# Kernel tuning notes

Measured on AMD Instinct MI355X. Metric: run time of the kernel, lower is better.

## Reference

```python
import math
import jax
import jax.numpy as jnp
from jax import lax
import numpy as np


D_MODEL = 2048
BATCH = 2
SEQ = 4096
DEPTH = 4

GRID_W = 64
CTX_LEN = 256
N_EVEN = (DEPTH + 1) // 2
N_ODD = DEPTH // 2
EPS = 1e-6

GLA_HEADS = 4
GLA_DK = 128
GLA_DV = 256
GLA_GATE_RANK = 16
GLA_TAU = 16.0
GLA_CHUNK = 64
SC_WIDTH = 1024
DA_HEADS = 8
DA_DQK = 64
DA_DV = 128
ROPE_BASE = 10000.0
ROPE_PAIRS = DA_DQK // 4
Q_BLOCK = 128
ML_HEADS = 4
ML_DK = 128
ML_DV = 256
ML_CHUNK = 64
D_FF = 5632

EVEN_SIZES = (GLA_HEADS * GLA_DK, GLA_HEADS * GLA_DK, GLA_HEADS * GLA_DV, GLA_HEADS * GLA_DV,
              2 * GLA_GATE_RANK, SC_WIDTH, SC_WIDTH, SC_WIDTH)
ODD_SIZES = (DA_HEADS * 2 * DA_DQK, DA_HEADS * 2 * DA_DQK, DA_HEADS * DA_DV,
             ML_HEADS * ML_DK, ML_HEADS * ML_DK, ML_HEADS * ML_DV, ML_HEADS * ML_DV, 4 * ML_HEADS)
EVEN_IN = sum(EVEN_SIZES)
ODD_IN = sum(ODD_SIZES)
EVEN_MIX = GLA_HEADS * GLA_DV + SC_WIDTH
ODD_MIX = DA_HEADS * DA_DV + ML_HEADS * ML_DV


def _rmsnorm(x, g):
    xf = x.astype(jnp.float32)
    y = xf * lax.rsqrt(jnp.mean(xf * xf, axis=-1, keepdims=True) + EPS)
    return (y * g.astype(jnp.float32)).astype(x.dtype)


def _dwconv3(x, w):
    xp = jnp.pad(x, ((0, 0), (1, 1), (0, 0)))
    return xp[:, :-2] * w[0] + xp[:, 1:-1] * w[1] + xp[:, 2:] * w[2]


def _split(a, sizes):
    idx = [int(i) for i in np.cumsum(sizes)[:-1]]
    return jnp.split(a, idx, axis=-1)


def _to_heads(a, h):
    b, n, _ = a.shape
    return a.reshape(b, n, h, -1).transpose(0, 2, 1, 3)


def _from_heads(a):
    b, h, n, d = a.shape
    return a.transpose(0, 2, 1, 3).reshape(b, n, h * d)


def _to_chunks(a, size):
    n = a.shape[2]
    a = a.reshape(a.shape[:2] + (n // size, size) + a.shape[3:])
    return jnp.moveaxis(a, 2, 0).astype(jnp.float32)


def _from_chunks(o):
    o = jnp.moveaxis(o, 0, 2)
    return o.reshape(o.shape[:2] + (-1, o.shape[-1]))


def _gla_scan(q, k, v, g, s0):
    L = GLA_CHUNK
    mask = jnp.tril(jnp.ones((L, L), dtype=bool))[:, :, None]

    def step(S, inp):
        qc, kc, vc, gc = inp
        b = jnp.cumsum(gc, axis=2)
        o_inter = jnp.einsum('bhld,bhde->bhle', qc * jnp.exp(b), S)
        rel = jnp.where(mask, b[:, :, :, None, :] - b[:, :, None, :, :], -jnp.inf)
        A = jnp.einsum('bhijd,bhjd->bhij', qc[:, :, :, None, :] * jnp.exp(rel), kc)
        o_intra = jnp.einsum('bhij,bhje->bhie', A, vc)
        b_last = b[:, :, -1:, :]
        S_new = jnp.exp(b_last[:, :, 0, :])[..., None] * S + jnp.einsum(
            'bhld,bhle->bhde', kc * jnp.exp(b_last - b), vc)
        return S_new, o_inter + o_intra

    S, o = lax.scan(step, s0, tuple(_to_chunks(a, L) for a in (q, k, v, g)))
    return _from_chunks(o), S


def _mlstm_scan(q, k, v, ig, fg, state):
    L = ML_CHUNK
    mask = jnp.tril(jnp.ones((L, L), dtype=bool))

    def step(carry, inp):
        C, n, m = carry
        qc, kc, vc, ic, fc = inp
        b = jnp.cumsum(jax.nn.log_sigmoid(fc), axis=-1)
        a = b + m[..., None]
        dmat = jnp.where(mask, b[..., :, None] - b[..., None, :] + ic[..., None, :], -jnp.inf)
        m_t = jnp.maximum(a, jnp.max(dmat, axis=-1))
        w_inter = jnp.exp(a - m_t)
        s = jnp.einsum('bhtd,bhsd->bhts', qc, kc) * jnp.exp(dmat - m_t[..., None])
        num = w_inter[..., None] * jnp.einsum('bhtd,bhde->bhte', qc, C) + jnp.einsum('bhts,bhse->bhte', s, vc)
        den = w_inter * jnp.einsum('bhtd,bhd->bht', qc, n) + jnp.sum(s, axis=-1)
        h = num / jnp.maximum(jnp.abs(den), jnp.exp(-m_t))[..., None]
        b_last = b[..., -1]
        g_s = b_last[..., None] - b + ic
        m_new = jnp.maximum(b_last + m, jnp.max(g_s, axis=-1))
        carry_decay = jnp.exp(b_last + m - m_new)
        w_s = jnp.exp(g_s - m_new[..., None])
        C_new = carry_decay[..., None, None] * C + jnp.einsum('bhs,bhsd,bhse->bhde', w_s, kc, vc)
        n_new = carry_decay[..., None] * n + jnp.einsum('bhs,bhsd->bhd', w_s, kc)
        return (C_new, n_new, m_new), h

    state, h = lax.scan(step, state, tuple(_to_chunks(a, L) for a in (q, k, v, ig, fg)))
    return _from_chunks(h), state


def _bidir_prefix_scan(scan_fn, init, ctx_fwd, lat_fwd, ctx_bwd, lat_bwd):
    flip = lambda t: tuple(jnp.flip(a, axis=2) for a in t)
    oc_f, st_f = scan_fn(*ctx_fwd, init)
    ol_f, _ = scan_fn(*lat_fwd, st_f)
    oc_b, st_b = scan_fn(*flip(ctx_bwd), init)
    ol_b, _ = scan_fn(*flip(lat_bwd), st_b)
    return oc_f + jnp.flip(oc_b, axis=2), ol_f + jnp.flip(ol_b, axis=2)


def _axial_rope_tables(n_lat):
    rows = n_lat // GRID_W
    row = jnp.repeat(jnp.arange(rows, dtype=jnp.float32), GRID_W)
    col = jnp.tile(jnp.arange(GRID_W, dtype=jnp.float32), rows)
    inv = jnp.power(ROPE_BASE, -jnp.arange(ROPE_PAIRS, dtype=jnp.float32) / ROPE_PAIRS)
    ang_r = row[:, None] * inv
    ang_c = col[:, None] * inv
    return (jnp.cos(ang_r), jnp.sin(ang_r), jnp.cos(ang_c), jnp.sin(ang_c))


def _rope_half(x, cos, sin):
    x1, x2 = jnp.split(x, 2, axis=-1)
    return jnp.concatenate([x1 * cos - x2 * sin, x1 * sin + x2 * cos], axis=-1)


def _axial_rope(x, tabs):
    cr, sr, cc, sc = (t[None, :, None, None, :] for t in tabs)
    xr, xc = jnp.split(x, 2, axis=-1)
    return jnp.concatenate([_rope_half(xr, cr, sr), _rope_half(xc, cc, sc)], axis=-1).astype(x.dtype)


def _diff_softmax(q, k, v, lam):
    s = jnp.einsum('bqhmd,bkhmd->bhmqk', q, k).astype(jnp.float32) * (DA_DQK ** -0.5)
    p = jax.nn.softmax(s, axis=-1)
    w = p[:, :, 0] - lam * p[:, :, 1]
    return jnp.einsum('bhqk,bkhe->bqhe', w.astype(v.dtype), v)


def _even_mixer(hc, hl, w_in, w_out, gate_w2, gate_b, gla_norm_g, sc_conv_w):
    def project(h):
        q, k, v, r, glr, sx, sb, scg = _split(h @ w_in, EVEN_SIZES)
        glr_f, glr_b = jnp.split(glr, 2, axis=-1)
        g_f = jax.nn.log_sigmoid(glr_f @ gate_w2[0] + gate_b[0]) / GLA_TAU
        g_b = jax.nn.log_sigmoid(glr_b @ gate_w2[1] + gate_b[1]) / GLA_TAU
        qkv = (_to_heads(q, GLA_HEADS) * (GLA_DK ** -0.5), _to_heads(k, GLA_HEADS), _to_heads(v, GLA_HEADS))
        conv_out = sb * _dwconv3(scg * sx, sc_conv_w)
        return qkv + (_to_heads(g_f, GLA_HEADS),), qkv + (_to_heads(g_b, GLA_HEADS),), r, conv_out

    fc, bc, rc, cc = project(hc)
    fl, bl, rl, cl = project(hl)
    bsz = hl.shape[0]
    init = jnp.zeros((bsz, GLA_HEADS, GLA_DK, GLA_DV), jnp.float32)
    oc, ol = _bidir_prefix_scan(_gla_scan, init, fc, fl, bc, bl)

    def finish(o, r, conv_out):
        o = _from_heads(_rmsnorm(o.astype(r.dtype), gla_norm_g)) * jax.nn.silu(r)
        return jnp.concatenate([o, conv_out], axis=-1) @ w_out

    return finish(oc, rc, cc), finish(ol, rl, cl)


def _odd_mixer(hc, hl, rope_tabs, layer, w_in, w_out, qn_g, kn_g, lam_p, subln_g,
               ml_conv_w, ml_gate_b, ml_norm_g):
    lam_init = 0.8 - 0.6 * math.exp(-0.3 * layer)
    lam = (jnp.exp(jnp.sum(lam_p[0] * lam_p[1]).astype(jnp.float32))
           - jnp.exp(jnp.sum(lam_p[2] * lam_p[3]).astype(jnp.float32)) + lam_init)

    def project(h, tabs):
        bsz, n, _ = h.shape
        dq, dk, dv, mq, mk, mv, mo, mg = _split(h @ w_in, ODD_SIZES)
        q = _rmsnorm(dq.reshape(bsz, n, DA_HEADS, 2, DA_DQK), qn_g)
        k = _rmsnorm(dk.reshape(bsz, n, DA_HEADS, 2, DA_DQK), kn_g)
        if tabs is not None:
            q = _axial_rope(q, tabs)
            k = _axial_rope(k, tabs)
        v = dv.reshape(bsz, n, DA_HEADS, DA_DV)
        mqk = jax.nn.silu(_dwconv3(jnp.concatenate([mq, mk], axis=-1), ml_conv_w))
        mq, mk = jnp.split(mqk, 2, axis=-1)
        gates = (mg + ml_gate_b).reshape(bsz, n, 2, 2, ML_HEADS)
        gates = jnp.moveaxis(gates, 1, -1).astype(jnp.float32)
        hq, hk, hv = _to_heads(mq, ML_HEADS), _to_heads(mk, ML_HEADS) * (ML_DK ** -0.5), _to_heads(mv, ML_HEADS)
        fwd = (hq, hk, hv, gates[:, 0, 0], gates[:, 0, 1])
        bwd = (hq, hk, hv, gates[:, 1, 0], gates[:, 1, 1])
        return (q, k, v), fwd, bwd, mo

    (qc, kc, vc), fc, bc, moc = project(hc, None)
    (ql, kl, vl), fl, bl, mol = project(hl, rope_tabs)

    da_c = _diff_softmax(qc, kc, vc, lam)
    bsz, n_lat = ql.shape[:2]
    k_all = jnp.concatenate([kc, kl], axis=1)
    v_all = jnp.concatenate([vc, vl], axis=1)
    qb = jnp.moveaxis(ql.reshape((bsz, n_lat // Q_BLOCK, Q_BLOCK) + ql.shape[2:]), 1, 0)
    da_l = lax.map(lambda qq: _diff_softmax(qq, k_all, v_all, lam), qb)
    da_l = jnp.moveaxis(da_l, 0, 1).reshape(bsz, n_lat, DA_HEADS, DA_DV)

    init = (jnp.zeros((bsz, ML_HEADS, ML_DK, ML_DV), jnp.float32),
            jnp.zeros((bsz, ML_HEADS, ML_DK), jnp.float32),
            jnp.zeros((bsz, ML_HEADS), jnp.float32))
    mc, ml = _bidir_prefix_scan(_mlstm_scan, init, fc, fl, bc, bl)

    def finish(da, m, mo):
        b_, n_ = da.shape[:2]
        da = (_rmsnorm(da, subln_g) * (1.0 - lam_init)).reshape(b_, n_, DA_HEADS * DA_DV)
        m = _from_heads(_rmsnorm(m.astype(mo.dtype), ml_norm_g)) * jax.nn.sigmoid(mo)
        return jnp.concatenate([da, m], axis=-1) @ w_out

    return finish(da_c, mc, moc), finish(da_l, ml, mol)


def _conv_ffn(h, w_up, conv_w, conv_b, w_down):
    gate, val = jnp.split(h @ w_up, 2, axis=-1)
    return (jax.nn.silu(_dwconv3(gate, conv_w) + conv_b) * val) @ w_down


def setup_inputs(seed: int = 0) -> dict:
    key = jax.random.key(seed)
    ks = iter(jax.random.split(key, 40))
    f32 = jnp.float32
    D = D_MODEL
    nrm = lambda shape, scale: scale * jax.random.normal(next(ks), shape, f32)
    gain = lambda shape: 1.0 + 0.02 * jax.random.normal(next(ks), shape, f32)
    ib = 0.1 * jax.random.normal(next(ks), (N_ODD, 2, 1, ML_HEADS), f32)
    fb = jax.random.uniform(next(ks), (N_ODD, 2, 1, ML_HEADS), f32, 3.0, 6.0)
    return {
        'x': nrm((BATCH, SEQ, D), 1.0),
        'c': nrm((BATCH, D), 1.0),
        'ctx': nrm((BATCH, CTX_LEN, D), 1.0),
        'c_ctx': nrm((D,), 1.0),
        'ada_w': nrm((DEPTH, D, 6 * D), 0.3 * D ** -0.5),
        'ada_b': nrm((DEPTH, 6 * D), 0.02),
        'norm1_g': gain((DEPTH, D)),
        'norm2_g': gain((DEPTH, D)),
        'ev_w_in': nrm((N_EVEN, D, EVEN_IN), D ** -0.5),
        'ev_w_out': nrm((N_EVEN, EVEN_MIX, D), EVEN_MIX ** -0.5),
        'gla_gate_w2': nrm((N_EVEN, 2, GLA_GATE_RANK, GLA_HEADS * GLA_DK), GLA_GATE_RANK ** -0.5),
        'gla_gate_b': nrm((N_EVEN, 2, GLA_HEADS * GLA_DK), 0.1),
        'gla_norm_g': gain((N_EVEN, GLA_DV)),
        'sc_conv_w': nrm((N_EVEN, 3, SC_WIDTH), 3 ** -0.5),
        'od_w_in': nrm((N_ODD, D, ODD_IN), D ** -0.5),
        'od_w_out': nrm((N_ODD, ODD_MIX, D), ODD_MIX ** -0.5),
        'da_qnorm_g': gain((N_ODD, DA_DQK)),
        'da_knorm_g': gain((N_ODD, DA_DQK)),
        'da_lambda': nrm((N_ODD, 4, DA_DQK), 0.1),
        'da_subln_g': gain((N_ODD, DA_DV)),
        'ml_conv_w': nrm((N_ODD, 3, 2 * ML_HEADS * ML_DK), 3 ** -0.5),
        'ml_gate_b': jnp.concatenate([ib, fb], axis=2).reshape(N_ODD, 4 * ML_HEADS),
        'ml_norm_g': gain((N_ODD, ML_DV)),
        'ffn_w_up': nrm((DEPTH, D, 2 * D_FF), D ** -0.5),
        'ffn_conv_w': nrm((DEPTH, 3, D_FF), 3 ** -0.5),
        'ffn_conv_b': nrm((DEPTH, D_FF), 0.02),
        'ffn_w_down': nrm((DEPTH, D_FF, D), D_FF ** -0.5),
    }


def reference(x, c, ctx, c_ctx, ada_w, ada_b, norm1_g, norm2_g, ev_w_in, ev_w_out, gla_gate_w2,
              gla_gate_b, gla_norm_g, sc_conv_w, od_w_in, od_w_out, da_qnorm_g, da_knorm_g, da_lambda,
              da_subln_g, ml_conv_w, ml_gate_b, ml_norm_g, ffn_w_up, ffn_conv_w, ffn_conv_b, ffn_w_down):
    n_lat = x.shape[1]
    rope_tabs = _axial_rope_tables(n_lat)
    xl, xc = x, ctx
    for layer in range(DEPTH):
        last = layer == DEPTH - 1
        mod_l = (jax.nn.silu(c) @ ada_w[layer] + ada_b[layer])[:, None, :]
        mod_c = (jax.nn.silu(c_ctx) @ ada_w[layer] + ada_b[layer])[None, None, :]
        sh1_l, sc1_l, g1_l, sh2_l, sc2_l, g2_l = jnp.split(mod_l, 6, axis=-1)
        sh1_c, sc1_c, g1_c, sh2_c, sc2_c, g2_c = jnp.split(mod_c, 6, axis=-1)

        hl = _rmsnorm(xl, norm1_g[layer]) * (1.0 + sc1_l) + sh1_l
        hc = _rmsnorm(xc, norm1_g[layer]) * (1.0 + sc1_c) + sh1_c
        if layer % 2 == 0:
            i = layer // 2
            oc, ol = _even_mixer(hc, hl, ev_w_in[i], ev_w_out[i], gla_gate_w2[i], gla_gate_b[i],
                                 gla_norm_g[i], sc_conv_w[i])
        else:
            i = layer // 2
            oc, ol = _odd_mixer(hc, hl, rope_tabs, layer, od_w_in[i], od_w_out[i], da_qnorm_g[i],
                                da_knorm_g[i], da_lambda[i], da_subln_g[i], ml_conv_w[i],
                                ml_gate_b[i], ml_norm_g[i])
        xl = xl + g1_l * ol
        hl = _rmsnorm(xl, norm2_g[layer]) * (1.0 + sc2_l) + sh2_l
        xl = xl + g2_l * _conv_ffn(hl, ffn_w_up[layer], ffn_conv_w[layer], ffn_conv_b[layer], ffn_w_down[layer])
        if not last:
            xc = xc + g1_c * oc
            hc = _rmsnorm(xc, norm2_g[layer]) * (1.0 + sc2_c) + sh2_c
            xc = xc + g2_c * _conv_ffn(hc, ffn_w_up[layer], ffn_conv_w[layer], ffn_conv_b[layer], ffn_w_down[layer])
    return xl
```

## Files before the change

kernel.hip:

```cpp
#include <hip/hip_runtime.h>
#include <cstdio>
#include <cstdint>
namespace pg8 {
#define PG8_LAS __attribute__((address_space(3)))
typedef unsigned short bf16_t;
typedef short bf16x8 __attribute__((ext_vector_type(8)));
typedef float f32x4 __attribute__((ext_vector_type(4)));
typedef unsigned u32x4 __attribute__((ext_vector_type(4)));
constexpr int BM = 256, BK = 64, HALF = 128, HTB = HALF * BK * 2  , STAGE_BYTES = 8 * HTB, NXCD = 8, WGM = 8;

__host__ __device__ __forceinline__ int lds_byte(int r, int c) { const int st = (r >> 4) * 2 + (c >> 5), rr = r & 15, cc = c & 31, ob = rr * 64 + cc * 2; return st * 1024 + (ob ^ (((ob >> 9) & 1) << 5)); }
__host__ __device__ __forceinline__ void stage_rc(int b, int& R, int& C) { const int st = b / 1024, sb = b % 1024, swz = sb ^ (((sb >> 9) & 1) << 5); R = (st >> 1) * 16 + swz / 64; C = (st & 1) * 32 + (swz % 64) / 2; }
__host__ __device__ __forceinline__ int perm32(int rho) { const int n = rho >> 4, i = rho & 15; return 8 * (i >> 2) + 4 * n + (i & 3); }

struct Unit { int pm, pn; };
struct Gemm { const bf16_t* A; const bf16_t* Bt; int M, N, K; };

struct StaticOrder {
    int nM, nN, nwg, G, c;
    __host__ __device__ void init(int M, int N, int G_, int c_) { nM = M / BM; nN = N / BM; nwg = nM * nN; G = G_; c = c_; }
    __host__ __device__ bool next(int i, Unit& u) const {
        const long L = (long)i * G + c; if (L >= nwg) return false;
        int wgid = (int)L; { const int q = nwg / NXCD, r = nwg % NXCD, xcd = wgid % NXCD, off = wgid / NXCD; wgid = (xcd < r ? xcd * (q + 1) : r * (q + 1) + (xcd - r) * q) + off; }
        const int nig = WGM * nN, gid = wgid / nig, fm = gid * WGM, gsz = (nM - fm) < WGM ? (nM - fm) : WGM;
        u.pm = fm + ((wgid % nig) % gsz); u.pn = (wgid % nig) / gsz; return true;
    }
    __device__ __forceinline__ void a_ready(const Unit&) const {}
    __device__ __forceinline__ void done(const Unit&) const {}
};
__device__ __forceinline__ unsigned cvt_pk_bf16(float lo, float hi) { unsigned r; asm volatile("v_cvt_pk_bf16_f32 %0, %1, %2" : "=v"(r) : "v"(lo), "v"(hi)); return r; }

struct EpiStore {
    static constexpr bool PERM = true, AFTER_DRAIN = false;
    bf16_t* O; int ldc;
    __device__ __forceinline__ void operator()(const f32x4 (&acc)[2][2][4][2], const Unit& u, int wr, int wc, int fr, int fq) const {
        const int row0 = u.pm * BM + wr * 64 + fr, col0 = u.pn * BM + wc * 32 + 8 * fq;
#pragma unroll
        for (int ai = 0; ai < 2; ++ai)
#pragma unroll
            for (int m = 0; m < 4; ++m) { bf16_t* rowp = O + (size_t)(row0 + ai * HALF + m * 16) * ldc + col0;
#pragma unroll
                for (int bj = 0; bj < 2; ++bj) { const f32x4 v0 = acc[ai][bj][m][0], v1 = acc[ai][bj][m][1];
                    u32x4 w; w.x = cvt_pk_bf16(v0[0], v0[1]); w.y = cvt_pk_bf16(v0[2], v0[3]); w.z = cvt_pk_bf16(v1[0], v1[1]); w.w = cvt_pk_bf16(v1[2], v1[3]);
                    *(u32x4*)(rowp + bj * HALF) = w; } }
    }
};
struct EpiResid {
    static constexpr bool PERM = false, AFTER_DRAIN = false;
    float* X; const float* gate; float* out; int final_; int dry;
    __device__ __forceinline__ void operator()(const f32x4 (&acc)[2][2][4][2], const Unit& u, int wr, int wc, int fr, int fq) const {
        if (final_ && u.pm >= 32) return;
        const int mi = u.pm < 32 ? (u.pm >> 4) : 2;
        const float* g = gate + (size_t)mi * 12288;
        const int row0 = u.pm * BM + wr * 64 + fr, col0 = u.pn * BM + wc * 32 + 4 * fq;
        f32x4 gv[2][2];
#pragma unroll
        for (int bj = 0; bj < 2; ++bj)
#pragma unroll
            for (int n = 0; n < 2; ++n) gv[bj][n] = *(const f32x4*)(g + col0 + bj * HALF + n * 16);
        if (dry && gv[0][0][0] != 1.2345e30f) return;
#pragma unroll
        for (int ai = 0; ai < 2; ++ai)
#pragma unroll
            for (int m = 0; m < 4; ++m) { const size_t ro = (size_t)(row0 + ai * HALF + m * 16) * 2048 + col0; const float* xr = X + ro; float* orow = (final_ ? out : X) + ro;
#pragma unroll
                for (int bj = 0; bj < 2; ++bj)
#pragma unroll
                    for (int n = 0; n < 2; ++n) { const f32x4 xv = *(const f32x4*)(xr + bj * HALF + n * 16); *(f32x4*)(orow + bj * HALF + n * 16) = xv + gv[bj][n] * acc[ai][bj][m][n]; } }
    }
};
template <class Epi, class Sched, bool ALIGN_EPI = false, bool SP2 = false>
__device__ __forceinline__ void gemm_phase(PG8_LAS unsigned char* lds, const Gemm g, const Sched& S, const Epi& E) {
    int tid = threadIdx.x; asm volatile("" : "+v"(tid));
    const int wid = __builtin_amdgcn_readfirstlane(tid >> 6), lane = tid & 63, wr = wid >> 2, wc = wid & 3, fr = lane & 15, fq = lane >> 4;
    const int K = g.K, nt = K / BK;
    unsigned voffA[2], voffB[2];
#pragma unroll
    for (int i = 0; i < 2; ++i) { int R, C; stage_rc(tid * 16 + i * 8192, R, C); const int Rb = Epi::PERM ? ((R & ~31) + perm32(R & 31)) : R;
        voffA[i] = (unsigned)(R * K + C) * 2u; voffB[i] = (unsigned)(Rb * K + C) * 2u; }
    const size_t kstep = (size_t)(BK * 2);
    const size_t hstep = (size_t)HALF * K * 2;
    const size_t tstep = 2 * hstep;
    const unsigned ldsw = (unsigned)wid * 1024u;
    const int aoff = lds_byte(wr * 64 + fr, fq * 8), boff = lds_byte(wc * 32 + fr, fq * 8);
#define PG8_SA(b, h) (((b) * 2 + (h)) * HTB)
#define PG8_SB(b, h) ((4 + (b) * 2 + (h)) * HTB)
#define PG8_STAGE(bufoff, gbase, voff) do { _Pragma("unroll") for (int _i = 0; _i < 2; ++_i) \
        __builtin_amdgcn_global_load_lds((const unsigned*)((const char*)(gbase) + (voff)[_i]), (PG8_LAS unsigned*)(lds + (bufoff) + ldsw + _i * 8192), 16, 0, 0); } while (0)
#define PG8_LDA(dst, b, h) do { _Pragma("unroll") for (int m = 0; m < 4; ++m) _Pragma("unroll") for (int k = 0; k < 2; ++k) dst[m][k] = *(const PG8_LAS bf16x8*)(lds + PG8_SA(b, h) + aoff + m * 2048 + k * 1024); } while (0)
#define PG8_LDB(dst, b, h) do { _Pragma("unroll") for (int n = 0; n < 2; ++n) _Pragma("unroll") for (int k = 0; k < 2; ++k) dst[n][k] = *(const PG8_LAS bf16x8*)(lds + PG8_SB(b, h) + boff + n * 2048 + k * 1024); } while (0)
#define PG8_MMA(ai, bj, At, Bt) do { __builtin_amdgcn_s_setprio(1); _Pragma("unroll") for (int m = 0; m < 4; ++m) _Pragma("unroll") for (int n = 0; n < 2; ++n) _Pragma("unroll") for (int k = 0; k < 2; ++k) \
        acc[ai][bj][m][n] = __builtin_amdgcn_mfma_f32_16x16x32_bf16(Bt[n][k], At[m][k], acc[ai][bj][m][n], 0, 0, 0); __builtin_amdgcn_s_setprio(0); } while (0)
#define PG8_WAIT_V(n) asm volatile("s_waitcnt vmcnt(" #n ")" ::: "memory")
#define PG8_WAIT_L(n) asm volatile("s_waitcnt lgkmcnt(" #n ")" ::: "memory")
#define PG8_BAR __builtin_amdgcn_s_barrier()
#define PG8_SCHED __builtin_amdgcn_sched_barrier(0)
    Unit cur, nxt; int ui = 0;
    if (!S.next(0, cur)) return;
    f32x4 acc[2][2][4][2];
#pragma unroll
    for (int a = 0; a < 2; ++a)
#pragma unroll
        for (int b = 0; b < 2; ++b)
#pragma unroll
            for (int m = 0; m < 4; ++m)
#pragma unroll
                for (int n = 0; n < 2; ++n) acc[a][b][m][n] = (f32x4){0.f, 0.f, 0.f, 0.f};
    bf16x8 At[4][2], B0[2][2], B1[2][2];
    const char* cA = (const char*)g.A + (size_t)cur.pm * tstep; const char* cB = (const char*)g.Bt + (size_t)cur.pn * tstep;
    S.a_ready(cur);
    if constexpr (SP2) {
        PG8_STAGE(PG8_SB(0, 0), cB, voffB); PG8_STAGE(PG8_SB(0, 1), cB + hstep, voffB); PG8_STAGE(PG8_SA(0, 0), cA, voffA); PG8_STAGE(PG8_SA(0, 1), cA + hstep, voffA);
        if (wr == 1) PG8_BAR;
        PG8_WAIT_V(2); PG8_BAR;
        PG8_STAGE(PG8_SB(1, 0), cB + kstep, voffB); PG8_STAGE(PG8_SA(1, 0), cA + kstep, voffA); PG8_STAGE(PG8_SB(1, 1), cB + hstep + kstep, voffB);
        PG8_WAIT_V(6); PG8_BAR;
    } else {
        PG8_STAGE(PG8_SB(0, 0), cB, voffB); PG8_STAGE(PG8_SA(0, 0), cA, voffA); PG8_STAGE(PG8_SB(0, 1), cB + hstep, voffB); PG8_STAGE(PG8_SA(0, 1), cA + hstep, voffA);
        if (wr == 1) PG8_BAR;
        PG8_WAIT_V(4); PG8_BAR;
        PG8_STAGE(PG8_SB(1, 0), cB + kstep, voffB); PG8_STAGE(PG8_SA(1, 0), cA + kstep, voffA); PG8_STAGE(PG8_SB(1, 1), cB + hstep + kstep, voffB);
        PG8_WAIT_V(6); PG8_BAR;
    }
    for (;;) {
        const bool has_next = S.next(ui + 1, nxt);
        const char* nA = has_next ? (const char*)g.A + (size_t)nxt.pm * tstep : cA; const char* nB = has_next ? (const char*)g.Bt + (size_t)nxt.pn * tstep : cB;
        for (int t = 0; t < nt; t += 2) {
            const bool last = (t == nt - 2);
            const char* a1 = cA + (size_t)(t + 1) * kstep;
            const char* a2 = last ? nA : cA + (size_t)(t + 2) * kstep; const char* b2 = last ? nB : cB + (size_t)(t + 2) * kstep;
            const char* a3 = a2 + kstep; const char* b3 = b2 + kstep;
            if (last && has_next) S.a_ready(nxt);
            if constexpr (SP2) {
            PG8_LDB(B0, 0, 0); PG8_LDB(B1, 0, 1); PG8_SCHED; PG8_LDA(At, 0, 0); PG8_STAGE(PG8_SA(1, 1), a1 + hstep, voffA);
            PG8_WAIT_V(8); PG8_WAIT_L(0); PG8_BAR; PG8_MMA(0, 0, At, B0); PG8_MMA(0, 1, At, B1); PG8_BAR; PG8_SCHED;
            PG8_LDA(At, 0, 1); PG8_STAGE(PG8_SB(0, 0), b2, voffB); PG8_STAGE(PG8_SB(0, 1), b2 + hstep, voffB); PG8_STAGE(PG8_SA(0, 0), a2, voffA);
            PG8_WAIT_V(8); PG8_WAIT_L(0); PG8_BAR; PG8_MMA(1, 0, At, B0); PG8_MMA(1, 1, At, B1); PG8_BAR; PG8_SCHED;
            PG8_LDB(B0, 1, 0); PG8_LDB(B1, 1, 1); PG8_SCHED; PG8_LDA(At, 1, 0); PG8_STAGE(PG8_SA(0, 1), a2 + hstep, voffA);
            PG8_WAIT_V(8); PG8_WAIT_L(0); PG8_BAR; PG8_MMA(0, 0, At, B0); PG8_MMA(0, 1, At, B1); PG8_BAR; PG8_SCHED;
            PG8_LDA(At, 1, 1); PG8_STAGE(PG8_SB(1, 0), b3, voffB); PG8_STAGE(PG8_SB(1, 1), b3 + hstep, voffB); PG8_STAGE(PG8_SA(1, 0), a3, voffA);
            PG8_WAIT_V(8); PG8_WAIT_L(0); PG8_BAR; PG8_MMA(1, 0, At, B0); PG8_MMA(1, 1, At, B1); PG8_BAR; PG8_SCHED;
            } else {
            PG8_LDB(B0, 0, 0); PG8_SCHED; PG8_LDA(At, 0, 0); PG8_STAGE(PG8_SA(1, 1), a1 + hstep, voffA);
            PG8_WAIT_L(8); PG8_BAR; PG8_WAIT_L(0); PG8_MMA(0, 0, At, B0); PG8_BAR; PG8_SCHED;
            PG8_LDB(B1, 0, 1); PG8_STAGE(PG8_SB(0, 0), b2, voffB);
            PG8_BAR; PG8_WAIT_L(0); PG8_MMA(0, 1, At, B1); PG8_BAR;
            PG8_LDA(At, 0, 1); PG8_STAGE(PG8_SA(0, 0), a2, voffA);
            PG8_BAR; PG8_WAIT_L(0); PG8_MMA(1, 0, At, B0); PG8_BAR; PG8_SCHED;
            PG8_STAGE(PG8_SB(0, 1), b2 + hstep, voffB);
            PG8_WAIT_V(6); PG8_BAR; PG8_MMA(1, 1, At, B1); PG8_BAR;
            PG8_LDB(B0, 1, 0); PG8_SCHED; PG8_LDA(At, 1, 0); PG8_STAGE(PG8_SA(0, 1), a2 + hstep, voffA);
            PG8_WAIT_L(8); PG8_BAR; PG8_WAIT_L(0); PG8_MMA(0, 0, At, B0); PG8_BAR; PG8_SCHED;
            PG8_LDB(B1, 1, 1); PG8_STAGE(PG8_SB(1, 0), b3, voffB);
            PG8_BAR; PG8_WAIT_L(0); PG8_MMA(0, 1, At, B1); PG8_BAR;
            PG8_LDA(At, 1, 1); PG8_STAGE(PG8_SA(1, 0), a3, voffA);
            PG8_BAR; PG8_WAIT_L(0); PG8_MMA(1, 0, At, B0); PG8_BAR; PG8_SCHED;
            PG8_STAGE(PG8_SB(1, 1), b3 + hstep, voffB);
            PG8_WAIT_V(6); PG8_BAR; PG8_MMA(1, 1, At, B1); PG8_BAR;
            }
        }
        if constexpr (ALIGN_EPI) { if (wr == 0) PG8_BAR; }
        if constexpr (!Epi::AFTER_DRAIN) { E(acc, cur, wr, wc, fr, fq); S.done(cur); }
        if (!has_next) break;
#pragma unroll
        for (int a = 0; a < 2; ++a)
#pragma unroll
            for (int b = 0; b < 2; ++b)
#pragma unroll
                for (int m = 0; m < 4; ++m)
#pragma unroll
                    for (int n = 0; n < 2; ++n) acc[a][b][m][n] = (f32x4){0.f, 0.f, 0.f, 0.f};
        cur = nxt; cA = nA; cB = nB; ++ui;
        if constexpr (ALIGN_EPI) { if (wr == 1) PG8_BAR; }
    }
    PG8_WAIT_V(0);
    if constexpr (!ALIGN_EPI) { if (wr == 0) PG8_BAR; }
    PG8_BAR;
    if constexpr (Epi::AFTER_DRAIN) { E.fused(acc, cur, wr, wc, fr, fq, lds, wid, lane); S.done(cur); }
#undef PG8_SA
#undef PG8_SB
#undef PG8_STAGE
#undef PG8_LDA
#undef PG8_LDB
#undef PG8_MMA
#undef PG8_WAIT_V
#undef PG8_WAIT_L
#undef PG8_BAR
#undef PG8_SCHED
}
}
#define GAS __attribute__((address_space(1)))
#define LAS __attribute__((address_space(3)))
typedef unsigned short bf16;
typedef unsigned v4u __attribute__((ext_vector_type(4)));
typedef unsigned v2u __attribute__((ext_vector_type(2)));
typedef float f32x4 __attribute__((ext_vector_type(4)));
typedef float f32x16 __attribute__((ext_vector_type(16)));
typedef short bf16x8 __attribute__((ext_vector_type(8)));
typedef short s16x4 __attribute__((ext_vector_type(4)));
typedef GAS unsigned gu32;
#define RLX_AGENT __ATOMIC_RELAXED, __HIP_MEMORY_SCOPE_AGENT
#define XB_TMO      128
#define XB_XCNT(j)  (256  + 64 * (j))
#define XB_XSUB(j)  (1280 + 64 * (j))
#define XB_XGEN(j)  (2304 + 64 * (j))
#define XB_TOP      3328
#define XB_TOPGEN   3392
#define XCD_BAR_WORDS 3456
#define XB_SPIN_CAP (1u << 18)

__device__ __forceinline__ unsigned xb_ld(unsigned* p)              { return __hip_atomic_load(p, __ATOMIC_RELAXED, __HIP_MEMORY_SCOPE_AGENT); }
__device__ __forceinline__ unsigned xb_add(unsigned* p, unsigned v) { return __hip_atomic_fetch_add(p, v, __ATOMIC_RELAXED, __HIP_MEMORY_SCOPE_AGENT); }
__device__ __forceinline__ unsigned xb_xcc_id() { return (unsigned)__builtin_amdgcn_s_getreg((3 << 11) | 20) & 0xFu; }
#define XB_SPIN(cond, bar) do { unsigned _sp = 0; while (cond) { __builtin_amdgcn_s_sleep(1); \
    if ((++_sp & 255u) == 0u) { if (xb_ld(&(bar)[XB_TMO])) break; if (_sp > XB_SPIN_CAP) { atomicAdd(&(bar)[XB_TMO], 1u); break; } } } } while (0)

struct XcdBarrier {
    unsigned* bar; unsigned x;
    volatile LAS unsigned* st;
};

__device__ __forceinline__ XcdBarrier xcd_barrier_post(unsigned* bar, volatile LAS unsigned* st) {
    XcdBarrier b; b.bar = bar; b.x = xb_xcc_id(); b.st = st;
    if (threadIdx.x == 0) (void)xb_add(&bar[XB_XCNT(b.x)], 1u);
    return b;
}
__device__ __forceinline__ void xcd_barrier_complete(unsigned* bar, unsigned x, unsigned& nloc, unsigned& nx) {
    const unsigned G = gridDim.x * gridDim.y * gridDim.z;
    unsigned sum, cnt, mine, sp = 0u;
    for (;;) {
        sum = 0u; cnt = 0u; mine = 0u;
#pragma unroll
        for (unsigned j = 0; j < 16; ++j) { const unsigned c = xb_ld(&bar[XB_XCNT(j)]); sum += c; cnt += (c > 0u) ? 1u : 0u; mine = (j == x) ? c : mine; }
        if (sum == G) break;
        __builtin_amdgcn_s_sleep(1);
        if ((++sp & 255u) == 0u) { if (xb_ld(&bar[XB_TMO])) break; if (sp > XB_SPIN_CAP) { atomicAdd(&bar[XB_TMO], 1u); break; } }
    }
    nloc = mine > 0u ? mine : 1u; nx = cnt > 0u ? cnt : 1u;
}

__device__ __forceinline__ void xcd_barrier(const XcdBarrier& b) {
    asm volatile("s_waitcnt vmcnt(0)" ::: "memory");
    __syncthreads();
    if (threadIdx.x == 0) {
        unsigned* bar = b.bar;
        __builtin_amdgcn_s_waitcnt(0);
        unsigned nloc = b.st[0], nx = b.st[1];
        if (nloc == 0u) { xcd_barrier_complete(bar, b.x, nloc, nx); b.st[0] = nloc; b.st[1] = nx; }
        const unsigned old = xb_add(&bar[XB_XSUB(b.x)], 1u);
        const unsigned gen = old / nloc;
        if (old + 1u == (gen + 1u) * nloc) {
            __builtin_amdgcn_fence(__ATOMIC_RELEASE, "agent");
            asm volatile("s_waitcnt vmcnt(0)" ::: "memory");
            const unsigned og = xb_add(&bar[XB_TOP], 1u);
            const unsigned tg = og / nx;
            if (og + 1u == (tg + 1u) * nx) xb_add(&bar[XB_TOPGEN], 1u);
            else XB_SPIN(xb_ld(&bar[XB_TOPGEN]) == tg, bar);
            __builtin_amdgcn_fence(__ATOMIC_ACQUIRE, "agent");
            xb_add(&bar[XB_XGEN(b.x)], 1u);
            asm volatile("s_waitcnt vmcnt(0)" ::: "memory");
        } else {
            XB_SPIN(xb_ld(&bar[XB_XGEN(b.x)]) == gen, bar);
            __builtin_amdgcn_fence(__ATOMIC_ACQUIRE, "agent");
            asm volatile("s_waitcnt vmcnt(0)" ::: "memory");
        }
    }
    __syncthreads();
}
#ifndef ONE_LAUNCH
#define ONE_LAUNCH 1
#endif
#ifndef NLAYERS
#define NLAYERS 4
#endif
constexpr int DM = 2048, MR = 8704, NLATR = 8192;
constexpr int NINP = 6400, DFF = 5632, NUP = 11264, EVIN = 6176, ODIN = 6160;
constexpr int NWAVES = 8, NTHR = 512;
constexpr float EPS = 1e-6f;
constexpr int NCHUNK = 68;
constexpr int PPL = 11, NPH = 1 + 4 * PPL;
constexpr size_t MiB = 1ull << 20;
constexpr size_t WS_CTL = 0, CTL_BYTES = 1 * MiB;
constexpr size_t WS_MOD = 1 * MiB, WS_ROPE = 1 * MiB + 640 * 1024;
constexpr size_t WS_W = 4 * MiB, W_LAYER = 99 * MiB, W_OUT = 25 * MiB, W_UP = 33 * MiB, W_DN = 77 * MiB;
constexpr size_t WS_XS = 400 * MiB, WS_H = 468 * MiB, WS_MIX = 502 * MiB, WS_P = 536 * MiB, WS_U = 644 * MiB, WS_ACT = 832 * MiB;
constexpr size_t WS_QR = 926 * MiB, WS_KR = 943 * MiB, WS_MQK = 960 * MiB, WS_DST = 977 * MiB, WS_SST = 1113 * MiB, WS_SM = 1181 * MiB, WS_END = 1186 * MiB;
constexpr size_t SM_GAM = 0, SM_DN = 1 * MiB, SM_NIN = 2 * MiB, SM_BL = 3 * MiB, SM_ML = 3 * MiB + 8192, SM_MIN = 3 * MiB + 16384;
constexpr int CW_BAR = 4096;
constexpr int LDS_BYTES = 147456, MISC_OFF = 131072 + 320;

struct Args { const float* in[27]; float* out; unsigned char* ws; int ph_lo, ph_hi, li, pad; };

__device__ __forceinline__ float bf_lo(unsigned u) { return __builtin_bit_cast(float, u << 16); }
__device__ __forceinline__ float bf_hi(unsigned u) { return __builtin_bit_cast(float, u & 0xffff0000u); }
__device__ __forceinline__ float bf1(bf16 b) { return __builtin_bit_cast(float, (unsigned)b << 16); }
typedef float f32x2_t __attribute__((ext_vector_type(2))); typedef __bf16 bf16x2_t __attribute__((ext_vector_type(2)));
__device__ __forceinline__ unsigned pk2(float lo, float hi) { f32x2_t v = {lo, hi}; bf16x2_t b = __builtin_convertvector(v, bf16x2_t); return __builtin_bit_cast(unsigned, b); }
__device__ __forceinline__ bf16 f2bf(float f) { return (bf16)(pk2(f, 0.f) & 0xffffu); }
__device__ __forceinline__ void unpack8(const v4u w, float (&f)[8]) { f[0] = bf_lo(w.x); f[1] = bf_hi(w.x); f[2] = bf_lo(w.y); f[3] = bf_hi(w.y); f[4] = bf_lo(w.z); f[5] = bf_hi(w.z); f[6] = bf_lo(w.w); f[7] = bf_hi(w.w); }
__device__ __forceinline__ v4u pack8(const float (&f)[8]) { v4u w; w.x = pk2(f[0], f[1]); w.y = pk2(f[2], f[3]); w.z = pk2(f[4], f[5]); w.w = pk2(f[6], f[7]); return w; }
__device__ __forceinline__ float silu_f(float x) { return x / (1.f + __expf(-x)); }
__device__ __forceinline__ float sigmoid_f(float x) { return 1.f / (1.f + __expf(-x)); }
__device__ __forceinline__ float logsig_f(float z) { return fminf(z, 0.f) - log1pf(__expf(-fabsf(z))); }
__device__ __forceinline__ float wave_sum(float v) {
#pragma unroll
    for (int o = 1; o < 64; o <<= 1) v += __shfl_xor(v, o);
    return v;
}
__device__ __forceinline__ float wave_max(float v) {
#pragma unroll
    for (int o = 1; o < 64; o <<= 1) v = fmaxf(v, __shfl_xor(v, o));
    return v;
}
__device__ __forceinline__ float wave_scan_sum(float v, int dir, int lane) {
#pragma unroll
    for (int o = 1; o < 64; o <<= 1) { const float up = __shfl_up(v, o), dn = __shfl_down(v, o); if (dir == 0) { if (lane >= o) v += up; } else { if (lane + o < 64) v += dn; } }
    return v;
}
__device__ __forceinline__ float wave_scan_max(float v, int dir, int lane) {
#pragma unroll
    for (int o = 1; o < 64; o <<= 1) { const float up = __shfl_up(v, o), dn = __shfl_down(v, o); if (dir == 0) { if (lane >= o) v = fmaxf(v, up); } else { if (lane + o < 64) v = fmaxf(v, dn); } }
    return v;
}
__device__ __forceinline__ bool seq_start(int r) { return r < NLATR ? (r & 4095) == 0 : ((r - NLATR) & 255) == 0; }

__device__ __forceinline__ bf16x8 frag_row(LAS const unsigned char* base, int stride, int row0, int k0, int lane) {
    return *(LAS const bf16x8*)(base + (row0 + (lane & 31)) * stride + (k0 + 8 * (lane >> 5)) * 2);
}
__device__ __forceinline__ s16x4 tr4(LAS const unsigned char* p) { return __builtin_amdgcn_ds_read_tr16_b64_v4i16((LAS s16x4*)p); }
__device__ __forceinline__ bf16x8 frag_tr(LAS const unsigned char* base, int stride, int k0, int col0, int lane) {
    const int h = lane >> 5, blk = (lane >> 4) & 1, q = (lane & 15) >> 2, p = lane & 3;
    LAS const unsigned char* a = base + (k0 + 8 * h + q) * stride + (col0 + 16 * blk + 4 * p) * 2;
    const s16x4 lo = tr4(a), hi = tr4(a + 4 * stride);
    return (bf16x8){lo[0], lo[1], lo[2], lo[3], hi[0], hi[1], hi[2], hi[3]};
}
__device__ __forceinline__ bf16x8 frag_tr_perm(LAS const unsigned char* base, int stride, int k0, int col0, int lane) {
    const int h = lane >> 5, blk = (lane >> 4) & 1, q = (lane & 15) >> 2, p = lane & 3;
    LAS const unsigned char* a = base + (k0 + 4 * h + q) * stride + (col0 + 16 * blk + 4 * p) * 2;
    const s16x4 lo = tr4(a), hi = tr4(a + 8 * stride);
    return (bf16x8){lo[0], lo[1], lo[2], lo[3], hi[0], hi[1], hi[2], hi[3]};
}
#define MFMA32(a, b, c) __builtin_amdgcn_mfma_f32_32x32x16_bf16((a), (b), (c), 0, 0, 0)
__device__ __forceinline__ f32x16 zero16() { f32x16 z;
#pragma unroll
    for (int i = 0; i < 16; ++i) z[i] = 0.f;
    return z; }
__device__ __forceinline__ void load_tile(LAS unsigned char* dst, int ls, const bf16* src, size_t ld, int rows, int cols, int tid) {
    const int cpr = cols >> 3, n = rows * cpr;
    for (int c = tid; c < n; c += NTHR) { const int r = c / cpr, cc = c - r * cpr; *(LAS v4u*)(dst + r * ls + cc * 16) = *(const v4u*)(src + (size_t)r * ld + cc * 8); }
}

struct TrItem { const float* W; bf16* WT; int K, N, k0, n0; };
__device__ __forceinline__ void tr_issue(const TrItem& t, f32x4 (&v)[8], int lane) {
    const int n = t.n0 + 4 * (lane & 7);
#pragma unroll
    for (int i = 0; i < 8; ++i) { const int kk = 8 * i + (lane >> 3); v[i] = n < t.N ? *(const f32x4*)(t.W + (size_t)(t.k0 + kk) * t.N + n) : (f32x4){0.f, 0.f, 0.f, 0.f}; }
}
__device__ __forceinline__ void tr_finish(const TrItem& t, const f32x4 (&v)[8], LAS float* scr, int lane) {
#pragma unroll
    for (int i = 0; i < 8; ++i) { const int kk = 8 * i + (lane >> 3); LAS float* d = scr + kk * 33 + 4 * (lane & 7); d[0] = v[i].x; d[1] = v[i].y; d[2] = v[i].z; d[3] = v[i].w; }
    asm volatile("s_waitcnt lgkmcnt(0)" ::: "memory");
    const int c = lane & 7;
#pragma unroll
    for (int j = 0; j < 4; ++j) { const int nn = (lane >> 3) + 8 * j; const LAS float* s = scr + (8 * c) * 33 + nn;
        v4u o; o.x = pk2(s[0 * 33], s[1 * 33]); o.y = pk2(s[2 * 33], s[3 * 33]); o.z = pk2(s[4 * 33], s[5 * 33]); o.w = pk2(s[6 * 33], s[7 * 33]);
        *(v4u*)(t.WT + (size_t)(t.n0 + nn) * t.K + t.k0 + 8 * c) = o; }
    asm volatile("s_waitcnt lgkmcnt(0)" ::: "memory");
}
__device__ __forceinline__ void tr_decode(const Args& a, unsigned char* ws, int g, TrItem& t) {
    const int layer = g / 25344; int r = g - layer * 25344; const int li = layer >> 1;
    unsigned char* wb = ws + WS_W + (size_t)layer * W_LAYER;
    int nblk;
    if (r < 6400) { if (layer & 1) { t.W = a.in[14] + (size_t)li * DM * ODIN; t.N = ODIN; } else { t.W = a.in[8] + (size_t)li * DM * EVIN; t.N = EVIN; } t.WT = (bf16*)wb; t.K = DM; nblk = NINP / 32; }
    else if ((r -= 6400) < 2048) { t.W = (layer & 1 ? a.in[15] : a.in[9]) + (size_t)li * DM * DM; t.N = DM; t.WT = (bf16*)(wb + W_OUT); t.K = DM; nblk = DM / 32; }
    else if ((r -= 2048) < 11264) { t.W = a.in[23] + (size_t)layer * DM * NUP; t.N = NUP; t.WT = (bf16*)(wb + W_UP); t.K = DM; nblk = NUP / 32; }
    else { r -= 11264; t.W = a.in[26] + (size_t)layer * DFF * DM; t.N = DM; t.WT = (bf16*)(wb + W_DN); t.K = DFF; nblk = DM / 32; }
    const int kb = r / nblk, nb = r - kb * nblk; t.k0 = 64 * kb; t.n0 = 32 * nb;
}
__device__ __forceinline__ void ph_prologue(const Args& a, unsigned char* ws, LAS unsigned char* lds, int tid, int lane, int wave, int bid, int G) {
    float* MOD = (float*)(ws + WS_MOD);
    LAS float* vec = (LAS float*)(lds + 73728);
    LAS float* red = (LAS float*)(lds + 98304);
    for (int e = tid; e < 3 * DM; e += NTHR) { const float v = e < 2 * DM ? a.in[1][e] : a.in[3][e - 2 * DM]; vec[e] = silu_f(v); }
    __syncthreads();
    for (int it = bid; it < 4 * 192; it += G) {
        const int layer = it / 192, cg = it - layer * 192, col = cg * 64 + 4 * (lane & 15), rq = lane >> 4;
        const float* W = a.in[4] + (size_t)layer * DM * 12288 + col;
        f32x4 a0 = {0.f, 0.f, 0.f, 0.f}, a1 = a0, a2 = a0;
#pragma unroll 16
        for (int i = 0; i < 64; ++i) { const int kk = 256 * wave + 4 * i + rq; const f32x4 w4 = *(const f32x4*)(W + (size_t)kk * 12288);
            a0 += w4 * vec[kk]; a1 += w4 * vec[DM + kk]; a2 += w4 * vec[2 * DM + kk]; }
#pragma unroll
        for (int e = 0; e < 4; ++e) { a0[e] += __shfl_xor(a0[e], 16); a0[e] += __shfl_xor(a0[e], 32); a1[e] += __shfl_xor(a1[e], 16); a1[e] += __shfl_xor(a1[e], 32); a2[e] += __shfl_xor(a2[e], 16); a2[e] += __shfl_xor(a2[e], 32); }
        if (lane < 16) { *(LAS f32x4*)(red + (wave * 3 + 0) * 64 + 4 * lane) = a0; *(LAS f32x4*)(red + (wave * 3 + 1) * 64 + 4 * lane) = a1; *(LAS f32x4*)(red + (wave * 3 + 2) * 64 + 4 * lane) = a2; }
        __syncthreads();
        if (tid < 192) { const int j = tid >> 6, c = tid & 63; float s = a.in[5][layer * 12288 + cg * 64 + c];
#pragma unroll
            for (int w = 0; w < 8; ++w) s += red[(w * 3 + j) * 64 + c];
            MOD[(size_t)(layer * 3 + j) * 12288 + cg * 64 + c] = s; }
        __syncthreads();
    }
    if (bid == G - 1) { float* rope = (float*)(ws + WS_ROPE);
        for (int e = tid; e < 1024; e += NTHR) { const int pos = e >> 4, f = e & 15; const float inv = powf(10000.f, -(float)f / 16.f), ang = (float)pos * inv; rope[e] = cosf(ang); rope[1024 + e] = sinf(ang); } }
    { f32x4* XS = (f32x4*)(ws + WS_XS); const f32x4* x4 = (const f32x4*)a.in[0]; const f32x4* c4 = (const f32x4*)a.in[2];
      const int nl = NLATR * DM / 4, nt = MR * DM / 4, NTt = G * NTHR;
      for (int e = bid * NTHR + tid; e < nt; e += 2 * NTt) { const int e1 = e + NTt; const f32x4 v0 = e < nl ? x4[e] : c4[e - nl]; f32x4 v1 = v0; if (e1 < nt) v1 = e1 < nl ? x4[e1] : c4[e1 - nl]; XS[e] = v0; if (e1 < nt) XS[e1] = v1; } }
    LAS float* scr = (LAS float*)(lds + wave * 8448);
    const int gw = bid * NWAVES + wave, NGW = G * NWAVES;
    constexpr int NITEMS = 4 * 25344;
    TrItem cur, nxt; f32x4 va[8], vb[8];
    int g = gw;
    if (g < NITEMS) { tr_decode(a, ws, g, cur); tr_issue(cur, va, lane); }
    while (g < NITEMS) {
        const int g1 = g + NGW; if (g1 < NITEMS) { tr_decode(a, ws, g1, nxt); tr_issue(nxt, vb, lane); }
        tr_finish(cur, va, scr, lane);
        const int g2 = g1 + NGW; if (g1 < NITEMS) { if (g2 < NITEMS) { tr_decode(a, ws, g2, cur); tr_issue(cur, va, lane); } tr_finish(nxt, vb, scr, lane); }
        g = g2;
    }
}

__device__ __forceinline__ void ph_norm(const float* XS, const float* ng, const float* msh, const float* msc, bf16* H, int gw, int NGW, int lane) {
    for (int row = gw; row < MR; row += NGW) {
        const int mi = row < NLATR ? (row >> 12) : 2;
        const f32x4* xr = (const f32x4*)(XS + (size_t)row * DM) + lane;
        f32x4 v[8]; float ss = 0.f;
#pragma unroll
        for (int j = 0; j < 8; ++j) { v[j] = xr[64 * j]; ss += (v[j].x * v[j].x + v[j].y * v[j].y) + (v[j].z * v[j].z + v[j].w * v[j].w); }
        const float r = rsqrtf(wave_sum(ss) * (1.f / DM) + EPS);
#pragma unroll
        for (int j = 0; j < 8; ++j) { const int col = 4 * lane + 256 * j;
            const f32x4 g4 = *(const f32x4*)(ng + col), sc4 = *(const f32x4*)(msc + (size_t)mi * 12288 + col), sh4 = *(const f32x4*)(msh + (size_t)mi * 12288 + col);
            const f32x4 y = v[j] * r * g4 * (sc4 + 1.f) + sh4;
            v2u o; o.x = pk2(y.x, y.y); o.y = pk2(y.z, y.w);
            *(v2u*)(H + (size_t)row * DM + col) = o; }
    }
}

template <int MODE>
__device__ __forceinline__ void ph_conv(const bf16* SRC, const float* cw, const float* cb, bf16* DST, int gtid, int NT) {
    constexpr int NC = MODE == 0 ? DFF : 1024, NCG = NC / 8, NRB = MR / 16;
    constexpr int LDS_ = MODE == 0 ? NUP : NINP, LDD = MODE == 0 ? DFF : (MODE == 1 ? DM : 1024);
    for (int it = gtid; it < NRB * NCG; it += NT) {
        const int rb = it / NCG, cg = it - rb * NCG, r0 = rb * 16, c0 = cg * 8;
        float w0[8], w1[8], w2[8], bb[8];
#pragma unroll
        for (int j = 0; j < 8; ++j) { w0[j] = cw[c0 + j]; w1[j] = cw[NC + c0 + j]; w2[j] = cw[2 * NC + c0 + j]; bb[j] = MODE == 0 ? cb[c0 + j] : 0.f; }
        auto ld = [&](int r, float (&f)[8]) {
            if (MODE == 0) { unpack8(*(const v4u*)(SRC + (size_t)r * LDS_ + c0), f); }
            else if (MODE == 1) { float s1[8], s2[8]; unpack8(*(const v4u*)(SRC + (size_t)r * LDS_ + 3104 + c0), s1); unpack8(*(const v4u*)(SRC + (size_t)r * LDS_ + 5152 + c0), s2);
#pragma unroll
                for (int j = 0; j < 8; ++j) f[j] = s1[j] * s2[j]; }
            else { unpack8(*(const v4u*)(SRC + (size_t)r * LDS_ + 3072 + c0), f); }
        };
        float prev[8], cur[8], nxt[8];
        if (!seq_start(r0)) ld(r0 - 1, prev); else {
#pragma unroll
            for (int j = 0; j < 8; ++j) prev[j] = 0.f; }
        ld(r0, cur);
#pragma unroll 2
        for (int i = 0; i < 16; ++i) {
            const int r = r0 + i;
            if (i < 15 || !seq_start(r0 + 16)) ld(r + 1, nxt); else {
#pragma unroll
                for (int j = 0; j < 8; ++j) nxt[j] = 0.f; }
            float o[8];
            if (MODE == 0) { float vv[8]; unpack8(*(const v4u*)(SRC + (size_t)r * LDS_ + DFF + c0), vv);
#pragma unroll
                for (int j = 0; j < 8; ++j) o[j] = silu_f(w0[j] * prev[j] + w1[j] * cur[j] + w2[j] * nxt[j] + bb[j]) * vv[j]; }
            else if (MODE == 1) { float vv[8]; unpack8(*(const v4u*)(SRC + (size_t)r * LDS_ + 4128 + c0), vv);
#pragma unroll
                for (int j = 0; j < 8; ++j) o[j] = (w0[j] * prev[j] + w1[j] * cur[j] + w2[j] * nxt[j]) * vv[j]; }
            else { const float sc = c0 >= 512 ? 0.08838834764831845f : 1.f;
#pragma unroll
                for (int j = 0; j < 8; ++j) o[j] = silu_f(w0[j] * prev[j] + w1[j] * cur[j] + w2[j] * nxt[j]) * sc; }
            *(v4u*)(DST + (size_t)r * LDD + (MODE == 1 ? 1024 : 0) + c0) = pack8(o);
#pragma unroll
            for (int j = 0; j < 8; ++j) { prev[j] = cur[j]; cur[j] = nxt[j]; }
        }
    }
}

__device__ __forceinline__ void ph_qkprep(const bf16* P, const float* qg, const float* kg, const float* rope, bf16* QR, bf16* KR, int gw, int NGW, int lane) {
    for (int it = gw; it < MR * 4; it += NGW) {
        const int row = it >> 2, qtr = it & 3, isk = qtr >> 1;
        float x[8]; unpack8(*(const v4u*)(P + (size_t)row * NINP + isk * 1024 + (qtr & 1) * 512 + 8 * lane), x);
        float ss = 0.f;
#pragma unroll
        for (int j = 0; j < 8; ++j) ss += x[j] * x[j];
        ss += __shfl_xor(ss, 1); ss += __shfl_xor(ss, 2); ss += __shfl_xor(ss, 4);
        const float r = rsqrtf(ss * (1.f / 64.f) + EPS);
        const int i = lane & 7; const float* gp = (isk ? kg : qg) + 8 * i;
        float y[8], o[8];
#pragma unroll
        for (int j = 0; j < 8; ++j) y[j] = x[j] * r * gp[j];
        if (row < NLATR) {
            const int t = row & 4095, pos = (i < 4) ? (t >> 6) : (t & 63), f0 = 8 * (i & 1);
#pragma unroll
            for (int j = 0; j < 8; ++j) { const float pj = __shfl_xor(y[j], 2), c = rope[pos * 16 + f0 + j], s = rope[1024 + pos * 16 + f0 + j];
                o[j] = (i & 2) ? (pj * s + y[j] * c) : (y[j] * c - pj * s); }
        } else {
#pragma unroll
            for (int j = 0; j < 8; ++j) o[j] = y[j]; }
        if (!isk) {
#pragma unroll
            for (int j = 0; j < 8; ++j) o[j] *= 0.18033688011112042f; }
        *(v4u*)((isk ? KR : QR) + (size_t)row * 1024 + (qtr & 1) * 512 + 8 * lane) = pack8(o);
    }
}

struct ScanP {
    const bf16* P; const bf16* MQK; bf16* MIX;
    const float* gw2; const float* gb;
    const float* mgb;
    const float* ng;
    float* DSTp; bf16* SSTp; float* GAM; float* DN; float* NIN; float* BL; float* ML; float* MINp;
};
__device__ __forceinline__ void scan_unit(int u, int& b, int& head, int& mm, int& rowbase) {
    b = u / 272; const int rem = u - b * 272; head = rem / 68; mm = rem - head * 68;
    rowbase = mm < 4 ? NLATR + b * 256 + 64 * mm : b * 4096 + 64 * (mm - 4);
}
__device__ __forceinline__ int scan_chunk(int mm, int dir) { return dir ? (mm < 4 ? 3 - mm : 71 - mm) : mm; }

__device__ __forceinline__ void gla_gates(const ScanP& s, LAS const float* glr, LAS float* tot, int head, int dir, int tid, float (&bb)[16], float& btot) {
    const int dk = tid & 127, grp = tid >> 7;
    float w2[16];
#pragma unroll
    for (int r = 0; r < 16; ++r) w2[r] = s.gw2[(dir * 16 + r) * 512 + head * 128 + dk];
    const float bias = s.gb[dir * 512 + head * 128 + dk];
#pragma unroll
    for (int tt = 0; tt < 16; ++tt) { const int t = 16 * grp + tt; float z = bias;
#pragma unroll
        for (int r = 0; r < 16; ++r) z += glr[t * 32 + dir * 16 + r] * w2[r];
        bb[tt] = logsig_f(z) * 0.0625f; }
    if (dir == 0) {
#pragma unroll
        for (int tt = 1; tt < 16; ++tt) bb[tt] += bb[tt - 1];
        tot[grp * 128 + dk] = bb[15];
    } else {
#pragma unroll
        for (int tt = 14; tt >= 0; --tt) bb[tt] += bb[tt + 1];
        tot[grp * 128 + dk] = bb[0];
    }
    __syncthreads();
    float off = 0.f; btot = 0.f;
#pragma unroll
    for (int g = 0; g < 4; ++g) { const float tv = tot[g * 128 + dk]; btot += tv; if (dir == 0 ? g < grp : g > grp) off += tv; }
#pragma unroll
    for (int tt = 0; tt < 16; ++tt) bb[tt] += off;
}

template <int MODE>
__device__ __forceinline__ void ph_scan_local(const ScanP& s, LAS unsigned char* lds, int tid, int lane, int wave, int bid, int G) {
    LAS unsigned char* Vs = lds; LAS unsigned char* Kh = lds + 33792;
    LAS float* glr = (LAS float*)(lds + 51200); LAS float* tot = (LAS float*)(lds + 59392); LAS float* wv = (LAS float*)(lds + 61440); LAS float* dnp = (LAS float*)(lds + 61696);
    const int dk = tid & 127, grp = tid >> 7;
    for (int u = bid; u < 544; u += G) {
        int b, head, mm, rowbase; scan_unit(u, b, head, mm, rowbase);
        load_tile(Vs, 528, s.P + (size_t)rowbase * NINP + (MODE ? 4096 : 1024) + head * 256, NINP, 64, 256, tid);
        if (MODE == 0) for (int e = tid; e < 2048; e += NTHR) glr[e] = bf1(s.P[(size_t)(rowbase + (e >> 5)) * NINP + 3072 + (e & 31)]);
        __syncthreads();
        for (int dir = 0; dir < 2; ++dir) {
            const int chain = (b * 4 + head) * 2 + dir, c = scan_chunk(mm, dir); const size_t cc = (size_t)chain * NCHUNK + c;
            if (MODE == 0) {
                float bb[16], btot; gla_gates(s, glr, tot, head, dir, tid, bb, btot);
#pragma unroll
                for (int tt = 0; tt < 16; ++tt) { const int t = 16 * grp + tt; const float kv = bf1(s.P[(size_t)(rowbase + t) * NINP + 512 + head * 128 + dk]) * __expf(btot - bb[tt]);
                    *(LAS bf16*)(Kh + t * 272 + dk * 2) = f2bf(kv); }
                if (grp == 0) s.GAM[cc * 128 + dk] = __expf(btot);
            } else {
                if (wave == 0) {
                    const float ig = bf1(s.P[(size_t)(rowbase + lane) * NINP + 6144 + dir * 8 + head]) + s.mgb[dir * 8 + head];
                    const float fg = bf1(s.P[(size_t)(rowbase + lane) * NINP + 6144 + dir * 8 + 4 + head]) + s.mgb[dir * 8 + 4 + head];
                    const float lf = logsig_f(fg), bcs = wave_scan_sum(lf, dir, lane), blast = wave_sum(lf);
                    const float gs = blast - bcs + ig, mloc = wave_max(gs);
                    wv[lane] = __expf(gs - mloc);
                    if (lane == 0) { s.BL[cc] = blast; s.ML[cc] = mloc; }
                }
                __syncthreads();
                float part = 0.f;
#pragma unroll
                for (int tt = 0; tt < 16; ++tt) { const int t = 16 * grp + tt; const float kv = bf1(s.MQK[(size_t)(rowbase + t) * 1024 + 512 + head * 128 + dk]) * wv[t];
                    *(LAS bf16*)(Kh + t * 272 + dk * 2) = f2bf(kv); part += kv; }
                dnp[grp * 128 + dk] = part;
            }
            __syncthreads();
            if (MODE == 1 && tid < 128) s.DN[cc * 128 + tid] = (dnp[tid] + dnp[128 + tid]) + (dnp[256 + tid] + dnp[384 + tid]);
            f32x16 acc[4];
#pragma unroll
            for (int nt = 0; nt < 4; ++nt) acc[nt] = zero16();
#pragma unroll
            for (int ks = 0; ks < 4; ++ks) { const bf16x8 af = frag_tr(Vs, 528, 16 * ks, 32 * wave, lane);
#pragma unroll
                for (int nt = 0; nt < 4; ++nt) { const bf16x8 bfr = frag_tr(Kh, 272, 16 * ks, 32 * nt, lane); acc[nt] = MFMA32(af, bfr, acc[nt]); } }
            float* D = s.DSTp + cc * 32768;
#pragma unroll
            for (int nt = 0; nt < 4; ++nt)
#pragma unroll
                for (int r = 0; r < 16; ++r) { const int dv = 32 * wave + (r & 3) + 8 * (r >> 2) + 4 * (lane >> 5); D[dv * 128 + 32 * nt + (lane & 31)] = acc[nt][r]; }
            __syncthreads();
        }
    }
}

template <int MODE>
__device__ __forceinline__ void ph_scan_carry(const ScanP& s, int gtid, int NT) {
    for (int e = gtid; e < 16 * 8192; e += NT) {
        const int chain = e >> 13, rem = e & 8191, dv = rem >> 5, dk = (rem & 31) * 4;
        f32x4 st = {0.f, 0.f, 0.f, 0.f}, nst = st; float m = 0.f;
        for (int c0 = 0; c0 < NCHUNK; c0 += 4) {
            f32x4 d[4], gm[4]; float bl[4], ml[4];
#pragma unroll
            for (int j = 0; j < 4; ++j) { const size_t cc = (size_t)chain * NCHUNK + c0 + j; d[j] = *(const f32x4*)(s.DSTp + cc * 32768 + dv * 128 + dk);
                if (MODE == 0) gm[j] = *(const f32x4*)(s.GAM + cc * 128 + dk);
                else { bl[j] = s.BL[cc]; ml[j] = s.ML[cc]; gm[j] = (dv == 0) ? *(const f32x4*)(s.DN + cc * 128 + dk) : (f32x4){0.f, 0.f, 0.f, 0.f}; } }
#pragma unroll
            for (int j = 0; j < 4; ++j) { const size_t cc = (size_t)chain * NCHUNK + c0 + j;
                v2u o; o.x = pk2(st.x, st.y); o.y = pk2(st.z, st.w); *(v2u*)(s.SSTp + cc * 32768 + dv * 128 + dk) = o;
                if (MODE == 0) st = gm[j] * st + d[j];
                else { if (dv == 0) { *(f32x4*)(s.NIN + cc * 128 + dk) = nst; if (dk == 0) s.MINp[cc] = m; }
                    const float mn = fmaxf(bl[j] + m, ml[j]), dec = __expf(bl[j] + m - mn), sc = __expf(ml[j] - mn);
                    st = st * dec + d[j] * sc; nst = nst * dec + gm[j] * sc; m = mn; } }
        }
    }
}

template <int MODE>
__device__ __forceinline__ void ph_scan_out(const ScanP& s, LAS unsigned char* lds, int tid, int lane, int wave, int bid, int G) {
    LAS unsigned char* Vs = lds; LAS unsigned char* Qx = lds + 33792; LAS unsigned char* Ki = lds + 51200; LAS unsigned char* Qi = lds + 68608; LAS unsigned char* Am = lds + 86016;
    LAS float* glr = (LAS float*)(lds + 95232); LAS float* tot = (LAS float*)(lds + 103424);
    LAS float* us = (LAS float*)(lds + 105472); LAS float* Mts = us + 64; LAS float* wint = us + 128; LAS float* thr = us + 192; LAS float* fac = us + 256; LAS float* qn = us + 320; LAS float* rs = us + 384;
    LAS float* qnp = (LAS float*)(lds + 107520);
    LAS float* Os = (LAS float*)lds;
    const int dk = tid & 127, grp = tid >> 7;
    for (int u = bid; u < 544; u += G) {
        int b, head, mm, rowbase; scan_unit(u, b, head, mm, rowbase);
        load_tile(Vs, 528, s.P + (size_t)rowbase * NINP + (MODE ? 4096 : 1024) + head * 256, NINP, 64, 256, tid);
        if (MODE == 0) { for (int e = tid; e < 2048; e += NTHR) glr[e] = bf1(s.P[(size_t)(rowbase + (e >> 5)) * NINP + 3072 + (e & 31)]); if (tid < 64) fac[tid] = 1.f; }
        f32x16 hsum[2]; hsum[0] = zero16(); hsum[1] = zero16();
        __syncthreads();
        for (int dir = 0; dir < 2; ++dir) {
            const int chain = (b * 4 + head) * 2 + dir, c = scan_chunk(mm, dir); const size_t cc = (size_t)chain * NCHUNK + c;
            if (MODE == 0) {
                float bb[16], btot; gla_gates(s, glr, tot, head, dir, tid, bb, btot);
#pragma unroll
                for (int tt = 0; tt < 16; ++tt) { const int t = 16 * grp + tt; const size_t ro = (size_t)(rowbase + t) * NINP + head * 128 + dk;
                    const float qv = bf1(s.P[ro]), kv = bf1(s.P[ro + 512]);
                    *(LAS bf16*)(Qx + t * 272 + dk * 2) = f2bf(qv * __expf(bb[tt]) * 0.08838834764831845f);
                    *(LAS bf16*)(Ki + t * 272 + dk * 2) = f2bf(kv * __expf(-bb[tt])); }
            } else {
                if (wave == 0) {
                    const float ig = bf1(s.P[(size_t)(rowbase + lane) * NINP + 6144 + dir * 8 + head]) + s.mgb[dir * 8 + head];
                    const float fg = bf1(s.P[(size_t)(rowbase + lane) * NINP + 6144 + dir * 8 + 4 + head]) + s.mgb[dir * 8 + 4 + head];
                    const float lf = logsig_f(fg), bcs = wave_scan_sum(lf, dir, lane);
                    const float uu = ig - bcs, pm = wave_scan_max(uu, dir, lane), min_ = s.MINp[cc], Mt = fmaxf(min_, pm);
                    us[lane] = uu; Mts[lane] = Mt; wint[lane] = __expf(min_ - Mt); thr[lane] = __expf(-bcs - Mt);
                }
                __syncthreads();
#pragma unroll
                for (int tt = 0; tt < 16; ++tt) { const int t = 16 * grp + tt; const size_t ro = (size_t)(rowbase + t) * 1024 + head * 128 + dk;
                    const bf16 qb = s.MQK[ro], kb = s.MQK[ro + 512];
                    *(LAS bf16*)(Qi + t * 272 + dk * 2) = qb; *(LAS bf16*)(Ki + t * 272 + dk * 2) = kb;
                    *(LAS bf16*)(Qx + t * 272 + dk * 2) = f2bf(bf1(qb) * wint[t]); }
                __syncthreads();
                { const int t = tid & 63, part = tid >> 6; float acc = 0.f;
#pragma unroll
                  for (int j = 0; j < 16; ++j) acc += bf1(*(LAS const bf16*)(Qi + t * 272 + (part * 16 + j) * 2)) * s.NIN[cc * 128 + part * 16 + j];
                  qnp[part * 64 + t] = acc; }
            }
            __syncthreads();
            if (MODE == 1 && tid < 64) { float q = 0.f;
#pragma unroll
                for (int p = 0; p < 8; ++p) q += qnp[p * 64 + tid];
                qn[tid] = q; }
            if (wave < 4) {
                const int ti = wave >> 1, tj = wave & 1; f32x16 acc = zero16();
#pragma unroll
                for (int ks = 0; ks < 8; ++ks) { const bf16x8 af = frag_row(MODE ? Qi : Qx, 272, 32 * ti, 16 * ks, lane), bfr = frag_row(Ki, 272, 32 * tj, 16 * ks, lane); acc = MFMA32(af, bfr, acc); }
                const int sidx = 32 * tj + (lane & 31);
                const float usv = MODE ? us[sidx] : 0.f;
#pragma unroll
                for (int r = 0; r < 16; ++r) { const int t = 32 * ti + (r & 3) + 8 * (r >> 2) + 4 * (lane >> 5);
                    const bool keep = dir == 0 ? (sidx <= t) : (sidx >= t);
                    float v = acc[r];
                    if (MODE == 1) v *= __expf(usv - Mts[t]);
                    v = keep ? v : 0.f;
                    *(LAS bf16*)(Am + t * 144 + sidx * 2) = f2bf(v);
                    if (MODE == 1) { float rsum = v; rsum += __shfl_xor(rsum, 1); rsum += __shfl_xor(rsum, 2); rsum += __shfl_xor(rsum, 4); rsum += __shfl_xor(rsum, 8); rsum += __shfl_xor(rsum, 16);
                        if ((lane & 31) == 0) rs[tj * 64 + t] = rsum; } }
            }
            __syncthreads();
            if (MODE == 1 && tid < 64) { const float den = wint[tid] * qn[tid] + rs[tid] + rs[64 + tid]; fac[tid] = 1.f / fmaxf(fabsf(den), thr[tid]); }
            f32x16 acc2[2]; acc2[0] = zero16(); acc2[1] = zero16();
            { const bf16* Sg = s.SSTp + cc * 32768 + (size_t)(32 * wave + (lane & 31)) * 128 + 8 * (lane >> 5);
#pragma unroll
              for (int ks = 0; ks < 8; ++ks) { const bf16x8 bfr = *(const bf16x8*)(Sg + 16 * ks);
#pragma unroll
                  for (int rt = 0; rt < 2; ++rt) { const bf16x8 af = frag_row(Qx, 272, 32 * rt, 16 * ks, lane); acc2[rt] = MFMA32(af, bfr, acc2[rt]); } } }
#pragma unroll
            for (int ks = 0; ks < 4; ++ks) { const bf16x8 bfr = frag_tr(Vs, 528, 16 * ks, 32 * wave, lane);
#pragma unroll
                for (int rt = 0; rt < 2; ++rt) { const bf16x8 af = frag_row(Am, 144, 32 * rt, 16 * ks, lane); acc2[rt] = MFMA32(af, bfr, acc2[rt]); } }
            __syncthreads();
#pragma unroll
            for (int rt = 0; rt < 2; ++rt)
#pragma unroll
                for (int r = 0; r < 16; ++r) { const int t = 32 * rt + (r & 3) + 8 * (r >> 2) + 4 * (lane >> 5); hsum[rt][r] += acc2[rt][r] * fac[t]; }
        }
        __syncthreads();
#pragma unroll
        for (int rt = 0; rt < 2; ++rt)
#pragma unroll
            for (int r = 0; r < 16; ++r) { const int t = 32 * rt + (r & 3) + 8 * (r >> 2) + 4 * (lane >> 5); Os[t * 260 + 32 * wave + (lane & 31)] = hsum[rt][r]; }
        __syncthreads();
        { const int t = tid >> 3, part = tid & 7; float o[32]; float ss = 0.f;
#pragma unroll
          for (int j = 0; j < 8; ++j) { const f32x4 v = *(LAS const f32x4*)(Os + t * 260 + 32 * part + 4 * j); o[4 * j] = v.x; o[4 * j + 1] = v.y; o[4 * j + 2] = v.z; o[4 * j + 3] = v.w; ss += (v.x * v.x + v.y * v.y) + (v.z * v.z + v.w * v.w); }
          ss += __shfl_xor(ss, 1); ss += __shfl_xor(ss, 2); ss += __shfl_xor(ss, 4);
          const float rn = rsqrtf(ss * (1.f / 256.f) + EPS);
          const size_t row = (size_t)(rowbase + t);
          const bf16* gsrc = s.P + row * NINP + (MODE ? 5120 : 2048) + head * 256 + 32 * part;
          bf16* dst = s.MIX + row * DM + (MODE ? 1024 : 0) + head * 256 + 32 * part;
#pragma unroll
          for (int j = 0; j < 4; ++j) { float gv[8], ov[8]; unpack8(*(const v4u*)(gsrc + 8 * j), gv);
#pragma unroll
              for (int e = 0; e < 8; ++e) { const float gt = MODE ? sigmoid_f(gv[e]) : silu_f(gv[e]); ov[e] = o[8 * j + e] * rn * s.ng[32 * part + 8 * j + e] * gt; }
              *(v4u*)(dst + 8 * j) = pack8(ov); } }
        __syncthreads();
    }
}

struct AttnP { const bf16* QR; const bf16* KR; const bf16* P; bf16* MIX; const float* lamp; const float* subg; const float* qg; const float* kg; float lam_init; };
__device__ __forceinline__ void ph_attn(const AttnP& p, LAS unsigned char* lds, int tid, int lane, int wave, int bid, int G) {
    const float l01 = wave_sum(p.lamp[lane] * p.lamp[64 + lane]), l23 = wave_sum(p.lamp[128 + lane] * p.lamp[192 + lane]);
    const float lam = __expf(l01) - __expf(l23) + p.lam_init;
    const float negm2 = -8.f * wave_max(fabsf(p.qg[lane])) * wave_max(fabsf(p.kg[lane])) * 1.4426950408889634f * 1.02f;
    const int r = lane & 31, h = lane >> 5, mp = wave >> 2, wq = wave & 3;
    LAS float* Ex = (LAS float*)lds;
    for (int u = bid; u < 544; u += G) {
        int b, hd, qrow0, nkt;
        if (u < 512) { b = u >> 8; hd = (u >> 5) & 7; qrow0 = b * 4096 + 128 * (u & 31); nkt = 68; }
        else { const int uu = u - 512; b = uu >> 4; hd = (uu >> 1) & 7; qrow0 = NLATR + b * 256 + 128 * (uu & 1); nkt = 4; }
        const int qrow = qrow0 + 32 * wq + r;
        bf16x8 Qf[4];
#pragma unroll
        for (int ks = 0; ks < 4; ++ks) Qf[ks] = *(const bf16x8*)(p.QR + (size_t)qrow * 1024 + (hd * 2 + mp) * 64 + 16 * ks + 8 * h);
        f32x16 O[4];
#pragma unroll
        for (int dt = 0; dt < 4; ++dt) O[dt] = zero16();
        float ls = 0.f;
        const int c0r = tid >> 4, c0c = tid & 15;
        v4u kr0, kr1, vr0, vr1;
        auto gload = [&](int kt) { const int krow = kt < 4 ? NLATR + b * 256 + 64 * kt : b * 4096 + 64 * (kt - 4);
            kr0 = *(const v4u*)(p.KR + (size_t)(krow + c0r) * 1024 + hd * 128 + c0c * 8); kr1 = *(const v4u*)(p.KR + (size_t)(krow + 32 + c0r) * 1024 + hd * 128 + c0c * 8);
            vr0 = *(const v4u*)(p.P + (size_t)(krow + c0r) * NINP + 2048 + hd * 128 + c0c * 8); vr1 = *(const v4u*)(p.P + (size_t)(krow + 32 + c0r) * NINP + 2048 + hd * 128 + c0c * 8); };
        auto lstore = [&](int buf) { LAS unsigned char* Kt = lds + buf * 17408; LAS unsigned char* Vt = lds + 34816 + buf * 17408;
            *(LAS v4u*)(Kt + c0r * 272 + c0c * 16) = kr0; *(LAS v4u*)(Kt + (32 + c0r) * 272 + c0c * 16) = kr1;
            *(LAS v4u*)(Vt + c0r * 272 + c0c * 16) = vr0; *(LAS v4u*)(Vt + (32 + c0r) * 272 + c0c * 16) = vr1; };
        gload(0); lstore(0);
        __syncthreads();
        for (int kt = 0; kt < nkt; ++kt) {
            const bool more = kt + 1 < nkt;
            if (more) gload(kt + 1);
            LAS const unsigned char* Kt = lds + (kt & 1) * 17408; LAS const unsigned char* Vt = lds + 34816 + (kt & 1) * 17408;
#pragma unroll
            for (int kb = 0; kb < 2; ++kb) {
                f32x16 S = zero16();
#pragma unroll
                for (int ks = 0; ks < 4; ++ks) { const bf16x8 a0 = frag_row(Kt, 272, 32 * kb, 64 * mp + 16 * ks, lane); S = MFMA32(a0, Qf[ks], S); }
                unsigned pf[8]; float lacc = 0.f;
#pragma unroll
                for (int i = 0; i < 8; ++i) { const float e0 = __builtin_amdgcn_exp2f(S[2 * i] + negm2), e1 = __builtin_amdgcn_exp2f(S[2 * i + 1] + negm2); lacc += e0 + e1; pf[i] = pk2(e0, e1); }
                ls += lacc;
                const bf16x8 P0 = __builtin_bit_cast(bf16x8, (v4u){pf[0], pf[1], pf[2], pf[3]}), P1 = __builtin_bit_cast(bf16x8, (v4u){pf[4], pf[5], pf[6], pf[7]});
#pragma unroll
                for (int dt = 0; dt < 4; ++dt) { const bf16x8 av0 = frag_tr_perm(Vt, 272, 32 * kb, 32 * dt, lane), av1 = frag_tr_perm(Vt, 272, 32 * kb + 16, 32 * dt, lane);
                    O[dt] = MFMA32(av0, P0, O[dt]); O[dt] = MFMA32(av1, P1, O[dt]); }
            }
            if (more) lstore((kt + 1) & 1);
            __syncthreads();
        }
        const float l = ls + __shfl_xor(ls, 32);
        if (mp == 1) { const float sc = lam / l;
#pragma unroll
            for (int dt = 0; dt < 4; ++dt)
#pragma unroll
                for (int i = 0; i < 16; ++i) Ex[(32 * wq + r) * 132 + 32 * dt + (i & 3) + 8 * (i >> 2) + 4 * h] = O[dt][i] * sc; }
        __syncthreads();
        if (mp == 0) { const float a0 = 1.f / l; float ss = 0.f;
#pragma unroll
            for (int dt = 0; dt < 4; ++dt)
#pragma unroll
                for (int i = 0; i < 16; ++i) { const float v = O[dt][i] * a0 - Ex[(32 * wq + r) * 132 + 32 * dt + (i & 3) + 8 * (i >> 2) + 4 * h]; O[dt][i] = v; ss += v * v; }
            ss += __shfl_xor(ss, 32);
            const float rn = rsqrtf(ss * (1.f / 128.f) + EPS) * (1.f - p.lam_init);
            bf16* dst = p.MIX + (size_t)qrow * DM + hd * 128;
#pragma unroll
            for (int dt = 0; dt < 4; ++dt)
#pragma unroll
                for (int g4 = 0; g4 < 4; ++g4) { const int dv0 = 32 * dt + 8 * g4 + 4 * h; const f32x4 sg = *(const f32x4*)(p.subg + dv0);
                    v2u o; o.x = pk2(O[dt][4 * g4] * rn * sg.x, O[dt][4 * g4 + 1] * rn * sg.y); o.y = pk2(O[dt][4 * g4 + 2] * rn * sg.z, O[dt][4 * g4 + 3] * rn * sg.w);
                    *(v2u*)(dst + dv0) = o; } }
        __syncthreads();
    }
}

#ifndef PHASE_MASK
#define PHASE_MASK 0xFFFFFFu
#endif
#define PM(j) ((PHASE_MASK >> (j)) & 1u)
#ifndef REP_MASK
#define REP_MASK 0u
#endif
#define REPS(j) ((((REP_MASK) >> (j)) & 1u) ? 2 : 1)
#define PH_BEGIN(j, k) if (PM(j) && IN(k)) for (int rep_ = 0; rep_ < REPS(j); ++rep_) { if (rep_) xcd_barrier(bar);
#define PH_END }
#define PHASE_BEGIN int tid = tid0, lane = lane0; asm volatile("" : "+v"(tid), "+v"(lane)); int wave = wave0, bid = bid0, G = G0; asm volatile("" : "+s"(wave), "+s"(bid), "+s"(G)); \
    unsigned char* ws = ws0; asm volatile("" : "+s"(ws)); const int gw = bid * NWAVES + wave, NGW = G * NWAVES, gtid = bid * NTHR + tid, NT = G * NTHR; (void)gw; (void)NGW; (void)gtid; (void)NT; (void)lane;
__device__ __forceinline__ void fill_scanp(ScanP& sp, const Args& a, unsigned char* ws, int li, bool even) {
    sp.P = (const bf16*)(ws + WS_P); sp.MQK = (const bf16*)(ws + WS_MQK); sp.MIX = (bf16*)(ws + WS_MIX);
    sp.gw2 = a.in[10] + (size_t)li * 2 * 16 * 512; sp.gb = a.in[11] + (size_t)li * 2 * 512; sp.mgb = a.in[21] + (size_t)li * 16;
    sp.ng = even ? a.in[12] + (size_t)li * 256 : a.in[22] + (size_t)li * 256;
    sp.DSTp = (float*)(ws + WS_DST); sp.SSTp = (bf16*)(ws + WS_SST); sp.GAM = (float*)(ws + WS_SM + SM_GAM); sp.DN = (float*)(ws + WS_SM + SM_DN); sp.NIN = (float*)(ws + WS_SM + SM_NIN);
    sp.BL = (float*)(ws + WS_SM + SM_BL); sp.ML = (float*)(ws + WS_SM + SM_ML); sp.MINp = (float*)(ws + WS_SM + SM_MIN);
}
__global__ void __launch_bounds__(NTHR, 2) fwd_kernel(Args a) {
    extern __shared__ __attribute__((aligned(16))) unsigned char lds_raw[];
    LAS unsigned char* lds = (LAS unsigned char*)lds_raw;
    const int tid0 = threadIdx.x, lane0 = tid0 & 63, wave0 = __builtin_amdgcn_readfirstlane(tid0 >> 6), bid0 = blockIdx.x, G0 = gridDim.x;
    unsigned char* ws0 = a.ws;
    volatile LAS unsigned* MISC = (volatile LAS unsigned*)(lds + MISC_OFF);
    if (tid0 < 32) MISC[tid0] = 0u;
    __syncthreads();
    XcdBarrier bar = xcd_barrier_post((unsigned*)(ws0 + WS_CTL) + CW_BAR + a.li * XCD_BAR_WORDS, MISC + 8);
    const int lo = a.ph_lo, hi = a.ph_hi;
#define IN(k) (lo <= (k) && (k) < hi)
#define SEAM(k) do { if (IN(k) && IN((k) + 1)) xcd_barrier(bar); } while (0)

    PH_BEGIN(11, 0) PHASE_BEGIN; ph_prologue(a, ws, lds, tid, lane, wave, bid, G); PH_END
    SEAM(0);
    for (int layer = 0; layer < NLAYERS; ++layer) {
        const int pb = 1 + layer * PPL, li = layer >> 1; const bool even = (layer & 1) == 0;
        const size_t mod_off = WS_MOD + (size_t)layer * 3 * 12288 * 4;
        const size_t wb_off = WS_W + (size_t)layer * W_LAYER;

        PH_BEGIN(0, pb + 0) PHASE_BEGIN; const float* mod = (const float*)(ws + mod_off);
            ph_norm((const float*)(ws + WS_XS), a.in[6] + (size_t)layer * DM, mod + 0 * DM, mod + 1 * DM, (bf16*)(ws + WS_H), gw, NGW, lane); }
        SEAM(pb + 0);
        PH_BEGIN(1, pb + 1) PHASE_BEGIN; pg8::Gemm g{(const bf16*)(ws + WS_H), (const bf16*)(ws + wb_off), MR, NINP, DM}; pg8::StaticOrder S; S.init(MR, NINP, G, bid); pg8::EpiStore E{(bf16*)(ws + WS_P), NINP};
            pg8::gemm_phase<pg8::EpiStore, pg8::StaticOrder, true, true>(lds, g, S, E); }
        SEAM(pb + 1);
        PH_BEGIN(2, pb + 2)
            if (even) {
                if (PM(12)) { PHASE_BEGIN; ph_conv<1>((const bf16*)(ws + WS_P), a.in[13] + (size_t)li * 3 * 1024, nullptr, (bf16*)(ws + WS_MIX), gtid, NT); }
                if (PM(13)) { PHASE_BEGIN; ScanP sp; fill_scanp(sp, a, ws, li, even); ph_scan_local<0>(sp, lds, tid, lane, wave, bid, G); }
            } else {
                if (PM(14)) { PHASE_BEGIN; ph_qkprep((const bf16*)(ws + WS_P), a.in[16] + (size_t)li * 64, a.in[17] + (size_t)li * 64, (const float*)(ws + WS_ROPE), (bf16*)(ws + WS_QR), (bf16*)(ws + WS_KR), gw, NGW, lane); }
                if (PM(15)) { PHASE_BEGIN; ph_conv<2>((const bf16*)(ws + WS_P), a.in[20] + (size_t)li * 3 * 1024, nullptr, (bf16*)(ws + WS_MQK), gtid, NT); }
            }
        }
        SEAM(pb + 2);
        PH_BEGIN(3, pb + 3) if (!even) { PHASE_BEGIN; ScanP sp; fill_scanp(sp, a, ws, li, even); ph_scan_local<1>(sp, lds, tid, lane, wave, bid, G); } }
        SEAM(pb + 3);
        PH_BEGIN(4, pb + 4) PHASE_BEGIN; ScanP sp; fill_scanp(sp, a, ws, li, even); if (even) ph_scan_carry<0>(sp, gtid, NT); else ph_scan_carry<1>(sp, gtid, NT); }
        SEAM(pb + 4);
        PH_BEGIN(5, pb + 5)
            if (even) { if (PM(16)) { PHASE_BEGIN; ScanP sp; fill_scanp(sp, a, ws, li, even); ph_scan_out<0>(sp, lds, tid, lane, wave, bid, G); } }
            else {
                if (PM(17)) { PHASE_BEGIN; AttnP ap{(const bf16*)(ws + WS_QR), (const bf16*)(ws + WS_KR), (const bf16*)(ws + WS_P), (bf16*)(ws + WS_MIX), a.in[18] + (size_t)li * 256, a.in[19] + (size_t)li * 128, a.in[16] + (size_t)li * 64, a.in[17] + (size_t)li * 64, 0.8f - 0.6f * expf(-0.3f * (float)layer)};
                    ph_attn(ap, lds, tid, lane, wave, bid, G); }
                if (PM(18)) { PHASE_BEGIN; ScanP sp; fill_scanp(sp, a, ws, li, even); ph_scan_out<1>(sp, lds, tid, lane, wave, bid, G); }
            }
        }
        SEAM(pb + 5);
        PH_BEGIN(6, pb + 6) PHASE_BEGIN; pg8::Gemm g{(const bf16*)(ws + WS_MIX), (const bf16*)(ws + wb_off + W_OUT), MR, DM, DM}; pg8::StaticOrder S; S.init(MR, DM, G, bid);
            pg8::EpiResid E{(float*)(ws + WS_XS), (const float*)(ws + mod_off) + 2 * DM, nullptr, 0, rep_};
            pg8::gemm_phase<pg8::EpiResid, pg8::StaticOrder, true, true>(lds, g, S, E); }
        SEAM(pb + 6);
        PH_BEGIN(7, pb + 7) PHASE_BEGIN; const float* mod = (const float*)(ws + mod_off);
            ph_norm((const float*)(ws + WS_XS), a.in[7] + (size_t)layer * DM, mod + 3 * DM, mod + 4 * DM, (bf16*)(ws + WS_H), gw, NGW, lane); }
        SEAM(pb + 7);
        PH_BEGIN(8, pb + 8) PHASE_BEGIN; pg8::Gemm g{(const bf16*)(ws + WS_H), (const bf16*)(ws + wb_off + W_UP), MR, NUP, DM}; pg8::StaticOrder S; S.init(MR, NUP, G, bid); pg8::EpiStore E{(bf16*)(ws + WS_U), NUP};
            pg8::gemm_phase<pg8::EpiStore, pg8::StaticOrder, true, true>(lds, g, S, E); }
        SEAM(pb + 8);
        PH_BEGIN(9, pb + 9) PHASE_BEGIN; ph_conv<0>((const bf16*)(ws + WS_U), a.in[24] + (size_t)layer * 3 * DFF, a.in[25] + (size_t)layer * DFF, (bf16*)(ws + WS_ACT), gtid, NT); }
        SEAM(pb + 9);
        PH_BEGIN(10, pb + 10) PHASE_BEGIN; pg8::Gemm g{(const bf16*)(ws + WS_ACT), (const bf16*)(ws + wb_off + W_DN), MR, DM, DFF}; pg8::StaticOrder S; S.init(MR, DM, G, bid);
            pg8::EpiResid E{(float*)(ws + WS_XS), (const float*)(ws + mod_off) + 5 * DM, a.out, layer == NLAYERS - 1 ? 1 : 0, rep_};
            pg8::gemm_phase<pg8::EpiResid, pg8::StaticOrder, true, true>(lds, g, S, E); }
        if (layer < NLAYERS - 1) SEAM(pb + 10);
    }
#undef IN
#undef SEAM
}

extern "C" void kernel_launch(void* const* d_in, const int* in_sizes, int n_in, void* d_out, int out_size, void* d_ws, size_t ws_size, hipStream_t stream) {
    static int grid = 0;
    if (grid == 0) {
        int dev = 0, cus = 0;
        if (n_in != 27 || out_size != NLATR * DM || ws_size < WS_END) { fprintf(stderr, "kernel_launch: unexpected problem (n_in %d out %d ws %zu)\n", n_in, out_size, ws_size); grid = -1; return; }
        if (hipGetDevice(&dev) != hipSuccess || hipDeviceGetAttribute(&cus, hipDeviceAttributeMultiprocessorCount, dev) != hipSuccess) { grid = -1; return; }
        if (hipFuncSetAttribute((const void*)fwd_kernel, hipFuncAttributeMaxDynamicSharedMemorySize, LDS_BYTES) != hipSuccess) { fprintf(stderr, "kernel_launch: hipFuncSetAttribute failed\n"); grid = -1; return; }
        int per_cu = 0;
        if (hipOccupancyMaxActiveBlocksPerMultiprocessor(&per_cu, (const void*)fwd_kernel, NTHR, LDS_BYTES) != hipSuccess || per_cu < 1) fprintf(stderr, "kernel_launch: occupancy query reports %d\n", per_cu);
        (void)hipGetLastError();
        grid = cus;
    }
    if (grid < 0) return;
    (void)hipMemsetAsync((char*)d_ws + WS_CTL, 0, CTL_BYTES, stream);
    Args a{};
    for (int i = 0; i < 27; ++i) a.in[i] = (const float*)d_in[i];
    a.out = (float*)d_out; a.ws = (unsigned char*)d_ws; a.pad = 0;
#if ONE_LAUNCH
    a.ph_lo = 0; a.ph_hi = 1 + NLAYERS * PPL; a.li = 0;
    hipLaunchKernelGGL(fwd_kernel, dim3(grid), dim3(NTHR), LDS_BYTES, stream, a);
#else
    for (int p = 0; p < 1 + NLAYERS * PPL; ++p) {
        const int k = p == 0 ? 0 : (p - 1) % PPL, layer = p == 0 ? 0 : (p - 1) / PPL;
        if (p > 0 && k == 3 && (layer & 1) == 0) continue;
        a.ph_lo = p; a.ph_hi = p + 1; a.li = p;
        hipLaunchKernelGGL(fwd_kernel, dim3(grid), dim3(NTHR), LDS_BYTES, stream, a);
    }
#endif
}
```

Baseline: 6.417 ms.

## Split-K context tiles, fuse conv-SiLU into up-proj epilogue, overlap weight conversion

Several changes to the persistent fused kernel. The out-proj and down-proj GEMMs now use a split-K schedule for the 512 context rows: partial sums go to a scratch buffer and are reduced inside the following norm phase. This balances the work tail across the grid. The depthwise conv + SiLU gating is fused into the up-projection epilogue, with the up-weights re-permuted so gate and value columns land in the same tile, and a small halo-fix phase patches tile boundary rows. Per-layer weight bf16 conversion moves from the prologue into idle blocks during the input-projection GEMM. These trade extra partial-sum traffic, LDS exchange and more complex scheduling for fewer full-size intermediate writes and better load balance.

```diff
diff --git a/kernel.hip b/kernel.hip
--- a/kernel.hip
+++ b/kernel.hip
@@ -13,7 +13,7 @@
 __host__ __device__ __forceinline__ void stage_rc(int b, int& R, int& C) { const int st = b / 1024, sb = b % 1024, swz = sb ^ (((sb >> 9) & 1) << 5); R = (st >> 1) * 16 + swz / 64; C = (st & 1) * 32 + (swz % 64) / 2; }
 __host__ __device__ __forceinline__ int perm32(int rho) { const int n = rho >> 4, i = rho & 15; return 8 * (i >> 2) + 4 * n + (i & 3); }
 
-struct Unit { int pm, pn; };
+struct Unit { int pm, pn, k0, nt; };
 struct Gemm { const bf16_t* A; const bf16_t* Bt; int M, N, K; };
 
 struct StaticOrder {
@@ -23,7 +23,7 @@
         const long L = (long)i * G + c; if (L >= nwg) return false;
         int wgid = (int)L; { const int q = nwg / NXCD, r = nwg % NXCD, xcd = wgid % NXCD, off = wgid / NXCD; wgid = (xcd < r ? xcd * (q + 1) : r * (q + 1) + (xcd - r) * q) + off; }
         const int nig = WGM * nN, gid = wgid / nig, fm = gid * WGM, gsz = (nM - fm) < WGM ? (nM - fm) : WGM;
-        u.pm = fm + ((wgid % nig) % gsz); u.pn = (wgid % nig) / gsz; return true;
+        u.pm = fm + ((wgid % nig) % gsz); u.pn = (wgid % nig) / gsz; u.k0 = 0; u.nt = 0; return true;
     }
     __device__ __forceinline__ void a_ready(const Unit&) const {}
     __device__ __forceinline__ void done(const Unit&) const {}
@@ -67,6 +67,104 @@
                 for (int bj = 0; bj < 2; ++bj)
 #pragma unroll
                     for (int n = 0; n < 2; ++n) { const f32x4 xv = *(const f32x4*)(xr + bj * HALF + n * 16); *(f32x4*)(orow + bj * HALF + n * 16) = xv + gv[bj][n] * acc[ai][bj][m][n]; } }
+    }
+};
+
+struct ResidOrder {
+    StaticOrder L; int G, c, nsub, ksub;
+    __device__ void init(int G_, int c_, int nsplit, int ksub_) { L.init(8192, 2048, G_, c_); G = G_; c = c_; nsub = 16 * nsplit; ksub = ksub_; }
+    __device__ bool next(int i, Unit& u) const {
+        const int nl = c < 256 ? (255 - c) / G + 1 : 0;
+        if (i < nl) return L.next(i, u);
+        const int s = (i - nl) * G + c; if (s >= nsub) return false;
+        const int tile = s & 15, j = s >> 4; u.pm = 32 + (tile >> 3); u.pn = tile & 7; u.k0 = j * ksub; u.nt = ksub / BK; return true;
+    }
+    __device__ __forceinline__ void a_ready(const Unit&) const {}
+    __device__ __forceinline__ void done(const Unit&) const {}
+};
+struct EpiResid2 {
+    static constexpr bool PERM = false, AFTER_DRAIN = false;
+    float* X; const float* gate; float* out; float* part; int final_; int ksub; int dry;
+    __device__ __forceinline__ void operator()(const f32x4 (&acc)[2][2][4][2], const Unit& u, int wr, int wc, int fr, int fq) const {
+        const int row0 = u.pm * BM + wr * 64 + fr, col0 = u.pn * BM + wc * 32 + 4 * fq;
+        if (u.pm >= 32) {
+            float* pb = part + ((size_t)(u.k0 / ksub) * 512 + (row0 - 8192)) * 2048 + col0;
+#pragma unroll
+            for (int ai = 0; ai < 2; ++ai)
+#pragma unroll
+                for (int m = 0; m < 4; ++m)
+#pragma unroll
+                    for (int bj = 0; bj < 2; ++bj)
+#pragma unroll
+                        for (int n = 0; n < 2; ++n) *(f32x4*)(pb + (size_t)(ai * HALF + m * 16) * 2048 + bj * HALF + n * 16) = acc[ai][bj][m][n];
+            return;
+        }
+        const float* g = gate + (size_t)(u.pm >> 4) * 12288;
+        f32x4 gv[2][2];
+#pragma unroll
+        for (int bj = 0; bj < 2; ++bj)
+#pragma unroll
+            for (int n = 0; n < 2; ++n) gv[bj][n] = *(const f32x4*)(g + col0 + bj * HALF + n * 16);
+        if (dry && gv[0][0][0] != 1.2345e30f) return;
+#pragma unroll
+        for (int ai = 0; ai < 2; ++ai)
+#pragma unroll
+            for (int m = 0; m < 4; ++m) { const size_t ro = (size_t)(row0 + ai * HALF + m * 16) * 2048 + col0; const float* xr = X + ro; float* orow = (final_ ? out : X) + ro;
+#pragma unroll
+                for (int bj = 0; bj < 2; ++bj)
+#pragma unroll
+                    for (int n = 0; n < 2; ++n) { const f32x4 xv = *(const f32x4*)(xr + bj * HALF + n * 16); *(f32x4*)(orow + bj * HALF + n * 16) = xv + gv[bj][n] * acc[ai][bj][m][n]; } }
+    }
+};
+
+struct EpiAct {
+    static constexpr bool PERM = true, AFTER_DRAIN = false;
+    bf16_t* ACT; const float* cw; const float* cb; float* halo; PG8_LAS float* exb; mutable int par;
+    __device__ __forceinline__ void operator()(const f32x4 (&acc)[2][2][4][2], const Unit& u, int wr, int wc, int fr, int fq) const {
+        const int lane = fq * 16 + fr, ch0 = wc * 32 + 8 * fq, chg = u.pn * 128 + ch0;
+        float w0[8], w1[8], w2[8], bb[8];
+#pragma unroll
+        for (int c = 0; c < 8; ++c) { w0[c] = cw[chg + c]; w1[c] = cw[5632 + chg + c]; w2[c] = cw[2 * 5632 + chg + c]; bb[c] = cb[chg + c]; }
+        PG8_LAS float* xb = exb + par * 1024; par ^= 1;
+#pragma unroll
+        for (int ai = 0; ai < 2; ++ai) { const int q = ai * 2 + wr;
+            if (fr == 0) {
+#pragma unroll
+                for (int n = 0; n < 2; ++n) *(PG8_LAS f32x4*)(xb + q * 128 + ch0 + 4 * n) = acc[ai][0][0][n]; }
+            if (fr == 15) {
+#pragma unroll
+                for (int n = 0; n < 2; ++n) *(PG8_LAS f32x4*)(xb + (4 + q) * 128 + ch0 + 4 * n) = acc[ai][0][3][n]; } }
+        asm volatile("s_waitcnt lgkmcnt(0)" ::: "memory"); __builtin_amdgcn_s_barrier(); asm volatile("" ::: "memory");
+        const int srcp = (lane & 48) | ((fr + 15) & 15), srcn = (lane & 48) | ((fr + 1) & 15);
+        float* hb = halo + (size_t)(u.pm * 44 + u.pn) * 768 + ch0;
+#pragma unroll
+        for (int ai = 0; ai < 2; ++ai) { const int q = ai * 2 + wr;
+            float pB[8], nB[8];
+#pragma unroll
+            for (int n = 0; n < 2; ++n) { const f32x4 p4 = q > 0 ? *(PG8_LAS const f32x4*)(xb + (4 + q - 1) * 128 + ch0 + 4 * n) : (f32x4){0.f, 0.f, 0.f, 0.f};
+                const f32x4 n4 = q < 3 ? *(PG8_LAS const f32x4*)(xb + (q + 1) * 128 + ch0 + 4 * n) : (f32x4){0.f, 0.f, 0.f, 0.f};
+#pragma unroll
+                for (int el = 0; el < 4; ++el) { pB[4 * n + el] = p4[el]; nB[4 * n + el] = n4[el]; } }
+#pragma unroll
+            for (int m = 0; m < 4; ++m) {
+                float o[8], cv[8];
+#pragma unroll
+                for (int c = 0; c < 8; ++c) { const int n = c >> 2, el = c & 3;
+                    const float x = acc[ai][0][m][n][el];
+                    const float sp = fr == 15 ? (m > 0 ? acc[ai][0][m > 0 ? m - 1 : 0][n][el] : pB[c]) : x;
+                    const float sn = fr == 0 ? (m < 3 ? acc[ai][0][m < 3 ? m + 1 : 3][n][el] : nB[c]) : x;
+                    const float pv = __shfl(sp, srcp), nv = __shfl(sn, srcn);
+                    cv[c] = w0[c] * pv + w1[c] * x + w2[c] * nv + bb[c];
+                    o[c] = cv[c] / (1.f + __expf(-cv[c])) * acc[ai][1][m][n][el]; }
+                const bool top = (q == 0 && m == 0 && fr == 0), bot = (q == 3 && m == 3 && fr == 15);
+                if (top || bot) { const int sl = top ? 0 : 1;
+#pragma unroll
+                    for (int n = 0; n < 2; ++n) { *(f32x4*)(hb + sl * 128 + 4 * n) = acc[ai][0][m][n]; *(f32x4*)(hb + (2 + sl) * 128 + 4 * n) = (f32x4){cv[4 * n], cv[4 * n + 1], cv[4 * n + 2], cv[4 * n + 3]}; *(f32x4*)(hb + (4 + sl) * 128 + 4 * n) = acc[ai][1][m][n]; }
+                } else {
+                    u32x4 w; w.x = cvt_pk_bf16(o[0], o[1]); w.y = cvt_pk_bf16(o[2], o[3]); w.z = cvt_pk_bf16(o[4], o[5]); w.w = cvt_pk_bf16(o[6], o[7]);
+                    *(u32x4*)(ACT + (size_t)(u.pm * BM + q * 64 + m * 16 + fr) * 5632 + chg) = w; }
+            }
+        }
     }
 };
 template <class Epi, class Sched, bool ALIGN_EPI = false, bool SP2 = false>
@@ -107,7 +205,7 @@
 #pragma unroll
                 for (int n = 0; n < 2; ++n) acc[a][b][m][n] = (f32x4){0.f, 0.f, 0.f, 0.f};
     bf16x8 At[4][2], B0[2][2], B1[2][2];
-    const char* cA = (const char*)g.A + (size_t)cur.pm * tstep; const char* cB = (const char*)g.Bt + (size_t)cur.pn * tstep;
+    const char* cA = (const char*)g.A + (size_t)cur.pm * tstep + (size_t)cur.k0 * 2; const char* cB = (const char*)g.Bt + (size_t)cur.pn * tstep + (size_t)cur.k0 * 2;
     S.a_ready(cur);
     if constexpr (SP2) {
         PG8_STAGE(PG8_SB(0, 0), cB, voffB); PG8_STAGE(PG8_SB(0, 1), cB + hstep, voffB); PG8_STAGE(PG8_SA(0, 0), cA, voffA); PG8_STAGE(PG8_SA(0, 1), cA + hstep, voffA);
@@ -124,9 +222,10 @@
     }
     for (;;) {
         const bool has_next = S.next(ui + 1, nxt);
-        const char* nA = has_next ? (const char*)g.A + (size_t)nxt.pm * tstep : cA; const char* nB = has_next ? (const char*)g.Bt + (size_t)nxt.pn * tstep : cB;
-        for (int t = 0; t < nt; t += 2) {
-            const bool last = (t == nt - 2);
+        const char* nA = has_next ? (const char*)g.A + (size_t)nxt.pm * tstep + (size_t)nxt.k0 * 2 : cA; const char* nB = has_next ? (const char*)g.Bt + (size_t)nxt.pn * tstep + (size_t)nxt.k0 * 2 : cB;
+        const int unt = cur.nt ? cur.nt : nt;
+        for (int t = 0; t < unt; t += 2) {
+            const bool last = (t == unt - 2);
             const char* a1 = cA + (size_t)(t + 1) * kstep;
             const char* a2 = last ? nA : cA + (size_t)(t + 2) * kstep; const char* b2 = last ? nB : cB + (size_t)(t + 2) * kstep;
             const char* a3 = a2 + kstep; const char* b3 = b2 + kstep;
@@ -350,7 +449,7 @@
     for (int c = tid; c < n; c += NTHR) { const int r = c / cpr, cc = c - r * cpr; *(LAS v4u*)(dst + r * ls + cc * 16) = *(const v4u*)(src + (size_t)r * ld + cc * 8); }
 }
 
-struct TrItem { const float* W; bf16* WT; int K, N, k0, n0; };
+struct TrItem { const float* W; bf16* WT; int K, N, k0, n0, dn0; };
 __device__ __forceinline__ void tr_issue(const TrItem& t, f32x4 (&v)[8], int lane) {
     const int n = t.n0 + 4 * (lane & 7);
 #pragma unroll
@@ -364,7 +463,7 @@
 #pragma unroll
     for (int j = 0; j < 4; ++j) { const int nn = (lane >> 3) + 8 * j; const LAS float* s = scr + (8 * c) * 33 + nn;
         v4u o; o.x = pk2(s[0 * 33], s[1 * 33]); o.y = pk2(s[2 * 33], s[3 * 33]); o.z = pk2(s[4 * 33], s[5 * 33]); o.w = pk2(s[6 * 33], s[7 * 33]);
-        *(v4u*)(t.WT + (size_t)(t.n0 + nn) * t.K + t.k0 + 8 * c) = o; }
+        *(v4u*)(t.WT + (size_t)(t.dn0 + nn) * t.K + t.k0 + 8 * c) = o; }
     asm volatile("s_waitcnt lgkmcnt(0)" ::: "memory");
 }
 __device__ __forceinline__ void tr_decode(const Args& a, unsigned char* ws, int g, TrItem& t) {
@@ -375,7 +474,20 @@
     else if ((r -= 6400) < 2048) { t.W = (layer & 1 ? a.in[15] : a.in[9]) + (size_t)li * DM * DM; t.N = DM; t.WT = (bf16*)(wb + W_OUT); t.K = DM; nblk = DM / 32; }
     else if ((r -= 2048) < 11264) { t.W = a.in[23] + (size_t)layer * DM * NUP; t.N = NUP; t.WT = (bf16*)(wb + W_UP); t.K = DM; nblk = NUP / 32; }
     else { r -= 11264; t.W = a.in[26] + (size_t)layer * DFF * DM; t.N = DM; t.WT = (bf16*)(wb + W_DN); t.K = DFF; nblk = DM / 32; }
-    const int kb = r / nblk, nb = r - kb * nblk; t.k0 = 64 * kb; t.n0 = 32 * nb;
+    const int kb = r / nblk, nb = r - kb * nblk; t.k0 = 64 * kb; t.n0 = 32 * nb; t.dn0 = t.n0;
+    if (t.N == NUP) { const int m0 = t.n0 < DFF ? t.n0 : t.n0 - DFF; t.dn0 = 256 * (m0 >> 7) + (t.n0 < DFF ? 0 : 128) + (m0 & 127); }
+}
+__device__ __forceinline__ void ph_convert(const Args& a, unsigned char* ws, LAS unsigned char* lds, int g_lo, int g_hi, int w, int nw, int wave, int lane) {
+    LAS float* scr = (LAS float*)(lds + wave * 8448);
+    TrItem cur, nxt; f32x4 va[8], vb[8];
+    int g = g_lo + w;
+    if (g < g_hi) { tr_decode(a, ws, g, cur); tr_issue(cur, va, lane); }
+    while (g < g_hi) {
+        const int g1 = g + nw; if (g1 < g_hi) { tr_decode(a, ws, g1, nxt); tr_issue(nxt, vb, lane); }
+        tr_finish(cur, va, scr, lane);
+        const int g2 = g1 + nw; if (g1 < g_hi) { if (g2 < g_hi) { tr_decode(a, ws, g2, cur); tr_issue(cur, va, lane); } tr_finish(nxt, vb, scr, lane); }
+        g = g2;
+    }
 }
 __device__ __forceinline__ void ph_prologue(const Args& a, unsigned char* ws, LAS unsigned char* lds, int tid, int lane, int wave, int bid, int G) {
     float* MOD = (float*)(ws + WS_MOD);
@@ -405,35 +517,39 @@
     { f32x4* XS = (f32x4*)(ws + WS_XS); const f32x4* x4 = (const f32x4*)a.in[0]; const f32x4* c4 = (const f32x4*)a.in[2];
       const int nl = NLATR * DM / 4, nt = MR * DM / 4, NTt = G * NTHR;
       for (int e = bid * NTHR + tid; e < nt; e += 2 * NTt) { const int e1 = e + NTt; const f32x4 v0 = e < nl ? x4[e] : c4[e - nl]; f32x4 v1 = v0; if (e1 < nt) v1 = e1 < nl ? x4[e1] : c4[e1 - nl]; XS[e] = v0; if (e1 < nt) XS[e1] = v1; } }
-    LAS float* scr = (LAS float*)(lds + wave * 8448);
-    const int gw = bid * NWAVES + wave, NGW = G * NWAVES;
-    constexpr int NITEMS = 4 * 25344;
-    TrItem cur, nxt; f32x4 va[8], vb[8];
-    int g = gw;
-    if (g < NITEMS) { tr_decode(a, ws, g, cur); tr_issue(cur, va, lane); }
-    while (g < NITEMS) {
-        const int g1 = g + NGW; if (g1 < NITEMS) { tr_decode(a, ws, g1, nxt); tr_issue(nxt, vb, lane); }
-        tr_finish(cur, va, scr, lane);
-        const int g2 = g1 + NGW; if (g1 < NITEMS) { if (g2 < NITEMS) { tr_decode(a, ws, g2, cur); tr_issue(cur, va, lane); } tr_finish(nxt, vb, scr, lane); }
-        g = g2;
-    }
-}
-
-__device__ __forceinline__ void ph_norm(const float* XS, const float* ng, const float* msh, const float* msc, bf16* H, int gw, int NGW, int lane) {
-    for (int row = gw; row < MR; row += NGW) {
-        const int mi = row < NLATR ? (row >> 12) : 2;
-        const f32x4* xr = (const f32x4*)(XS + (size_t)row * DM) + lane;
-        f32x4 v[8]; float ss = 0.f;
-#pragma unroll
-        for (int j = 0; j < 8; ++j) { v[j] = xr[64 * j]; ss += (v[j].x * v[j].x + v[j].y * v[j].y) + (v[j].z * v[j].z + v[j].w * v[j].w); }
-        const float r = rsqrtf(wave_sum(ss) * (1.f / DM) + EPS);
-#pragma unroll
-        for (int j = 0; j < 8; ++j) { const int col = 4 * lane + 256 * j;
-            const f32x4 g4 = *(const f32x4*)(ng + col), sc4 = *(const f32x4*)(msc + (size_t)mi * 12288 + col), sh4 = *(const f32x4*)(msh + (size_t)mi * 12288 + col);
-            const f32x4 y = v[j] * r * g4 * (sc4 + 1.f) + sh4;
-            v2u o; o.x = pk2(y.x, y.y); o.y = pk2(y.z, y.w);
-            *(v2u*)(H + (size_t)row * DM + col) = o; }
-    }
+    ph_convert(a, ws, lds, 0, 25344, bid * NWAVES + wave, G * NWAVES, wave, lane);
+}
+
+__device__ __forceinline__ void norm_row(float* XS, const float* ng, const float* msh, const float* msc, bf16* H, int row, int lane, const float* part, const float* pgate, int nsplit) {
+    const int mi = row < NLATR ? (row >> 12) : 2;
+    f32x4* xr = (f32x4*)(XS + (size_t)row * DM) + lane;
+    f32x4 v[8];
+#pragma unroll
+    for (int j = 0; j < 8; ++j) v[j] = xr[64 * j];
+    if (row >= NLATR && nsplit > 0) {
+        f32x4 sacc[8];
+#pragma unroll
+        for (int j = 0; j < 8; ++j) sacc[j] = (f32x4){0.f, 0.f, 0.f, 0.f};
+        for (int sp = 0; sp < nsplit; ++sp) { const f32x4* pr = (const f32x4*)(part + ((size_t)sp * 512 + (row - NLATR)) * DM) + lane;
+#pragma unroll
+            for (int j = 0; j < 8; ++j) sacc[j] += pr[64 * j]; }
+#pragma unroll
+        for (int j = 0; j < 8; ++j) { v[j] += *(const f32x4*)(pgate + 4 * lane + 256 * j) * sacc[j]; xr[64 * j] = v[j]; }
+    }
+    float ss = 0.f;
+#pragma unroll
+    for (int j = 0; j < 8; ++j) ss += (v[j].x * v[j].x + v[j].y * v[j].y) + (v[j].z * v[j].z + v[j].w * v[j].w);
+    const float r = rsqrtf(wave_sum(ss) * (1.f / DM) + EPS);
+#pragma unroll
+    for (int j = 0; j < 8; ++j) { const int col = 4 * lane + 256 * j;
+        const f32x4 g4 = *(const f32x4*)(ng + col), sc4 = *(const f32x4*)(msc + (size_t)mi * 12288 + col), sh4 = *(const f32x4*)(msh + (size_t)mi * 12288 + col);
+        const f32x4 y = v[j] * r * g4 * (sc4 + 1.f) + sh4;
+        v2u o; o.x = pk2(y.x, y.y); o.y = pk2(y.z, y.w);
+        *(v2u*)(H + (size_t)row * DM + col) = o; }
+}
+__device__ __forceinline__ void ph_norm(float* XS, const float* ng, const float* msh, const float* msc, bf16* H, int gw, int NGW, int lane, const float* part, const float* pgate, int nsplit) {
+    for (int cr = gw; cr < 2048; cr += NGW) if ((cr & 3) == 0) norm_row(XS, ng, msh, msc, H, NLATR + (cr >> 2), lane, part, pgate, nsplit);
+    for (int row = gw; row < NLATR; row += NGW) norm_row(XS, ng, msh, msc, H, row, lane, part, pgate, 0);
 }
 
 template <int MODE>
@@ -477,6 +593,19 @@
 #pragma unroll
             for (int j = 0; j < 8; ++j) { prev[j] = cur[j]; cur[j] = nxt[j]; }
         }
+    }
+}
+
+__device__ __forceinline__ void ph_act_fix(const float* halo, const float* cw, bf16* ACT, int gtid, int NT) {
+    for (int e = gtid; e < 34 * 44 * 256; e += NT) {
+        const int ch = e & 127, which = (e >> 7) & 1, tile = e >> 8, pm = tile / 44, pn = tile - pm * 44, chg = pn * 128 + ch;
+        const float* hb = halo + (size_t)tile * 768;
+        const int row = 256 * pm + (which ? 255 : 0);
+        float g = 0.f;
+        if (which == 0) { if (!seq_start(row)) g = halo[(size_t)(tile - 44) * 768 + 128 + ch] * cw[chg]; }
+        else { if (!seq_start(row + 1)) g = halo[(size_t)(tile + 44) * 768 + ch] * cw[2 * DFF + chg]; }
+        const float cv = hb[(2 + which) * 128 + ch] + g;
+        ACT[(size_t)row * DFF + chg] = f2bf(silu_f(cv) * hb[(4 + which) * 128 + ch]);
     }
 }
 
@@ -844,10 +973,12 @@
         const size_t wb_off = WS_W + (size_t)layer * W_LAYER;
 
         PH_BEGIN(0, pb + 0) PHASE_BEGIN; const float* mod = (const float*)(ws + mod_off);
-            ph_norm((const float*)(ws + WS_XS), a.in[6] + (size_t)layer * DM, mod + 0 * DM, mod + 1 * DM, (bf16*)(ws + WS_H), gw, NGW, lane); }
+            ph_norm((float*)(ws + WS_XS), a.in[6] + (size_t)layer * DM, mod + 0 * DM, mod + 1 * DM, (bf16*)(ws + WS_H), gw, NGW, lane, (const float*)(ws + WS_DST), mod - 3 * 12288 + 2 * 12288 + 5 * DM, layer > 0 ? 11 : 0); }
         SEAM(pb + 0);
         PH_BEGIN(1, pb + 1) PHASE_BEGIN; pg8::Gemm g{(const bf16*)(ws + WS_H), (const bf16*)(ws + wb_off), MR, NINP, DM}; pg8::StaticOrder S; S.init(MR, NINP, G, bid); pg8::EpiStore E{(bf16*)(ws + WS_P), NINP};
-            pg8::gemm_phase<pg8::EpiStore, pg8::StaticOrder, true, true>(lds, g, S, E); }
+            pg8::gemm_phase<pg8::EpiStore, pg8::StaticOrder, true, true>(lds, g, S, E);
+            if (layer + 1 < NLAYERS && G == 256 && bid >= 82) { __syncthreads(); ph_convert(a, ws, lds, (layer + 1) * 25344, (layer + 2) * 25344, (bid - 82) * NWAVES + wave, 174 * NWAVES, wave, lane); }
+            else if (layer + 1 < NLAYERS && G != 256) { __syncthreads(); ph_convert(a, ws, lds, (layer + 1) * 25344, (layer + 2) * 25344, bid * NWAVES + wave, G * NWAVES, wave, lane); } }
         SEAM(pb + 1);
         PH_BEGIN(2, pb + 2)
             if (even) {
@@ -867,26 +998,27 @@
             if (even) { if (PM(16)) { PHASE_BEGIN; ScanP sp; fill_scanp(sp, a, ws, li, even); ph_scan_out<0>(sp, lds, tid, lane, wave, bid, G); } }
             else {
                 if (PM(17)) { PHASE_BEGIN; AttnP ap{(const bf16*)(ws + WS_QR), (const bf16*)(ws + WS_KR), (const bf16*)(ws + WS_P), (bf16*)(ws + WS_MIX), a.in[18] + (size_t)li * 256, a.in[19] + (size_t)li * 128, a.in[16] + (size_t)li * 64, a.in[17] + (size_t)li * 64, 0.8f - 0.6f * expf(-0.3f * (float)layer)};
-                    ph_attn(ap, lds, tid, lane, wave, bid, G); }
+                    for (int r2 = 0; r2 < REPS(17); ++r2) { if (r2) __syncthreads(); ph_attn(ap, lds, tid, lane, wave, bid, G); } }
                 if (PM(18)) { PHASE_BEGIN; ScanP sp; fill_scanp(sp, a, ws, li, even); ph_scan_out<1>(sp, lds, tid, lane, wave, bid, G); }
             }
         }
         SEAM(pb + 5);
-        PH_BEGIN(6, pb + 6) PHASE_BEGIN; pg8::Gemm g{(const bf16*)(ws + WS_MIX), (const bf16*)(ws + wb_off + W_OUT), MR, DM, DM}; pg8::StaticOrder S; S.init(MR, DM, G, bid);
-            pg8::EpiResid E{(float*)(ws + WS_XS), (const float*)(ws + mod_off) + 2 * DM, nullptr, 0, rep_};
-            pg8::gemm_phase<pg8::EpiResid, pg8::StaticOrder, true, true>(lds, g, S, E); }
+        PH_BEGIN(6, pb + 6) PHASE_BEGIN; pg8::Gemm g{(const bf16*)(ws + WS_MIX), (const bf16*)(ws + wb_off + W_OUT), MR, DM, DM}; pg8::ResidOrder S; S.init(G, bid, layer < NLAYERS - 1 ? 8 : 0, 256);
+            pg8::EpiResid2 E{(float*)(ws + WS_XS), (const float*)(ws + mod_off) + 2 * DM, nullptr, (float*)(ws + WS_DST), 0, 256, rep_};
+            pg8::gemm_phase<pg8::EpiResid2, pg8::ResidOrder, true, true>(lds, g, S, E); }
         SEAM(pb + 6);
         PH_BEGIN(7, pb + 7) PHASE_BEGIN; const float* mod = (const float*)(ws + mod_off);
-            ph_norm((const float*)(ws + WS_XS), a.in[7] + (size_t)layer * DM, mod + 3 * DM, mod + 4 * DM, (bf16*)(ws + WS_H), gw, NGW, lane); }
+            ph_norm((float*)(ws + WS_XS), a.in[7] + (size_t)layer * DM, mod + 3 * DM, mod + 4 * DM, (bf16*)(ws + WS_H), gw, NGW, lane, (const float*)(ws + WS_DST), mod + 2 * 12288 + 2 * DM, layer < NLAYERS - 1 ? 8 : 0); }
         SEAM(pb + 7);
-        PH_BEGIN(8, pb + 8) PHASE_BEGIN; pg8::Gemm g{(const bf16*)(ws + WS_H), (const bf16*)(ws + wb_off + W_UP), MR, NUP, DM}; pg8::StaticOrder S; S.init(MR, NUP, G, bid); pg8::EpiStore E{(bf16*)(ws + WS_U), NUP};
-            pg8::gemm_phase<pg8::EpiStore, pg8::StaticOrder, true, true>(lds, g, S, E); }
+        PH_BEGIN(8, pb + 8) PHASE_BEGIN; pg8::Gemm g{(const bf16*)(ws + WS_H), (const bf16*)(ws + wb_off + W_UP), MR, NUP, DM}; pg8::StaticOrder S; S.init(MR, NUP, G, bid);
+            pg8::EpiAct E{(bf16*)(ws + WS_ACT), a.in[24] + (size_t)layer * 3 * DFF, a.in[25] + (size_t)layer * DFF, (float*)(ws + WS_U), (LAS float*)(lds + 131584), 0};
+            pg8::gemm_phase<pg8::EpiAct, pg8::StaticOrder, true, true>(lds, g, S, E); }
         SEAM(pb + 8);
-        PH_BEGIN(9, pb + 9) PHASE_BEGIN; ph_conv<0>((const bf16*)(ws + WS_U), a.in[24] + (size_t)layer * 3 * DFF, a.in[25] + (size_t)layer * DFF, (bf16*)(ws + WS_ACT), gtid, NT); }
+        PH_BEGIN(9, pb + 9) PHASE_BEGIN; ph_act_fix((const float*)(ws + WS_U), a.in[24] + (size_t)layer * 3 * DFF, (bf16*)(ws + WS_ACT), gtid, NT); }
         SEAM(pb + 9);
-        PH_BEGIN(10, pb + 10) PHASE_BEGIN; pg8::Gemm g{(const bf16*)(ws + WS_ACT), (const bf16*)(ws + wb_off + W_DN), MR, DM, DFF}; pg8::StaticOrder S; S.init(MR, DM, G, bid);
-            pg8::EpiResid E{(float*)(ws + WS_XS), (const float*)(ws + mod_off) + 5 * DM, a.out, layer == NLAYERS - 1 ? 1 : 0, rep_};
-            pg8::gemm_phase<pg8::EpiResid, pg8::StaticOrder, true, true>(lds, g, S, E); }
+        PH_BEGIN(10, pb + 10) PHASE_BEGIN; pg8::Gemm g{(const bf16*)(ws + WS_ACT), (const bf16*)(ws + wb_off + W_DN), MR, DM, DFF}; pg8::ResidOrder S; S.init(G, bid, layer < NLAYERS - 1 ? 11 : 0, 512);
+            pg8::EpiResid2 E{(float*)(ws + WS_XS), (const float*)(ws + mod_off) + 5 * DM, a.out, (float*)(ws + WS_DST), layer == NLAYERS - 1 ? 1 : 0, 512, rep_};
+            pg8::gemm_phase<pg8::EpiResid2, pg8::ResidOrder, true, true>(lds, g, S, E); }
         if (layer < NLAYERS - 1) SEAM(pb + 10);
     }
 #undef IN
```

Result: faster. 5.881 ms (-8.3%).
